# Kernel optimization log

Hardware: AMD Instinct MI355X
Metric: run time of the kernel (lower is better)

## Reference

```python
"""Two consecutive layers of a hybrid causal decoder trunk (mLSTM + retention | HGRN2, each followed by a causal ConvFFN), run for a prompt group and a sample group sharing the same weights.

Layer 0 (even): RMSNorm -> one combined input projection -> [mLSTM head group | retention head group] -> concat -> one output projection -> residual; RMSNorm -> ConvFFN -> residual.
Layer 1 (odd):  RMSNorm -> HGRN2 (combined q/f/i/g projection) -> output projection -> residual; RMSNorm -> ConvFFN -> residual.
Final RMSNorm. 16 learned meta tokens are prepended to prompt sequences (positions 0..15) and dropped from y_prompt.

Inputs:
  x_prompt       (BATCH, SEQ, D_MODEL)
  x_sample       (DEC_BATCH, DEC_SEQ, D_MODEL)   positions PAST_LEN .. PAST_LEN+DEC_SEQ-1
  state_mlstm_C  (N_EVEN, DEC_BATCH, H_A, DK_A, DV_A)  stabilised matrix memory, stored k-major (sum_s w_s k_s v_s^T)
  state_mlstm_n  (N_EVEN, DEC_BATCH, H_A, DK_A)        stabilised normaliser
  state_mlstm_m  (N_EVEN, DEC_BATCH, H_A)              running-max stabiliser
  state_ret_S    (N_EVEN, DEC_BATCH, H_B, DK_B, DV_B)  retention state
  state_hgrn_S   (N_ODD, DEC_BATCH, H_C, DK_C, DV_C)   HGRN2 expanded state
  state_ffn_conv (DEPTH, DEC_BATCH, CONV_W-1, D_FF)    last up-projected rows of the ConvFFN conv branch
  then all weights.
Returns the tuple
  (y_prompt (BATCH, SEQ, D_MODEL), y_sample (DEC_BATCH, DEC_SEQ, D_MODEL),
   mlstm_C_prompt (N_EVEN, BATCH, H_A, DK_A, DV_A), mlstm_C_sample (N_EVEN, DEC_BATCH, H_A, DK_A, DV_A),
   mlstm_n_prompt (N_EVEN, BATCH, H_A, DK_A),       mlstm_n_sample (N_EVEN, DEC_BATCH, H_A, DK_A),
   mlstm_m_prompt (N_EVEN, BATCH, H_A),             mlstm_m_sample (N_EVEN, DEC_BATCH, H_A),
   ret_S_prompt (N_EVEN, BATCH, H_B, DK_B, DV_B),   ret_S_sample (N_EVEN, DEC_BATCH, H_B, DK_B, DV_B),
   hgrn_S_prompt (N_ODD, BATCH, H_C, DK_C, DV_C),   hgrn_S_sample (N_ODD, DEC_BATCH, H_C, DK_C, DV_C),
   ffn_conv_prompt (DEPTH, BATCH, CONV_W-1, D_FF),  ffn_conv_sample (DEPTH, DEC_BATCH, CONV_W-1, D_FF))
"""
import jax, jax.numpy as jnp
from jax import lax

D_MODEL = 1024
BATCH = 8
SEQ = 2048
DEPTH = 2
DEC_BATCH = 128
DEC_SEQ = 8
PAST_LEN = 16384

N_META = 16
N_EVEN = (DEPTH + 1) // 2
N_ODD = DEPTH // 2
H_A = 4
DK_A = D_MODEL // (2 * H_A)
DV_A = D_MODEL // (2 * H_A)
H_B = 4
DK_B = D_MODEL // (2 * H_B)
DV_B = D_MODEL // (2 * H_B)
DK_C = 128
H_C = D_MODEL // DK_C
DV_C = D_MODEL // H_C
D_FF = 2816
CONV_W = 3
CHUNK_A = 128
CHUNK_B = 128
CHUNK_C = 32
ROPE_BASE = 10000.0
EPS = 1e-6
F_BIAS_LO = 3.0
F_BIAS_HI = 6.0
AB_SIZES = (H_A * DK_A, H_A * DK_A, H_A * DV_A, H_A * DV_A, H_A, H_A, H_B * DK_B, H_B * DK_B, H_B * DV_B, H_B * DV_B)
C_SIZES = (H_C * DK_C, H_C * DK_C, H_C * DV_C, H_C * DV_C)
MIX_AB = H_A * DV_A + H_B * DV_B


def split_cols(z, sizes):
    out, start = [], 0
    for s in sizes:
        out.append(z[..., start:start + s])
        start += s
    return out


def rms_norm(x, gain):
    xf = x.astype(jnp.float32)
    y = xf * lax.rsqrt(jnp.mean(xf * xf, axis=-1, keepdims=True) + EPS)
    return (y * gain.astype(jnp.float32)).astype(x.dtype)


def head_layer_norm(h, gain):
    mu = jnp.mean(h, axis=-1, keepdims=True)
    c = h - mu
    y = c * lax.rsqrt(jnp.mean(c * c, axis=-1, keepdims=True) + EPS)
    return y.reshape(h.shape[:2] + (-1,)) * gain.astype(jnp.float32)


def head_rms_norm(h, gain):
    y = h * lax.rsqrt(jnp.mean(h * h, axis=-1, keepdims=True) + EPS)
    return y.reshape(h.shape[:2] + (-1,)) * gain.astype(jnp.float32)


def rotary(x, pos):
    half = x.shape[-1] // 2
    inv = 1.0 / (ROPE_BASE ** jnp.linspace(0.0, 1.0, half, dtype=jnp.float32))
    ang = pos[:, None] * inv[None, :]
    cos = jnp.cos(ang)[None, :, None, :]
    sin = jnp.sin(ang)[None, :, None, :]
    x1, x2 = x[..., :half], x[..., half:]
    return jnp.concatenate([x1 * cos - x2 * sin, x2 * cos + x1 * sin], axis=-1)


def run_blocks(step, state, xs, chunk, prompt):
    if not prompt:
        return step(state, *xs)
    state, y_meta = step(state, *(a[:, :N_META] for a in xs))

    def to_chunks(a):
        a = a[:, N_META:]
        bsz, t = a.shape[:2]
        return jnp.moveaxis(a.reshape((bsz, t // chunk, chunk) + a.shape[2:]), 1, 0)

    state, ys = lax.scan(lambda s, c: step(s, *c), state, tuple(to_chunks(a) for a in xs))
    ys = jnp.moveaxis(ys, 0, 1)
    ys = ys.reshape((ys.shape[0], ys.shape[1] * ys.shape[2]) + ys.shape[3:])
    return state, jnp.concatenate([y_meta, ys], axis=1)


def mlstm_block(state, q, k, v, li, lf):
    c0, n0, m0 = state
    L = q.shape[1]
    causal = jnp.tril(jnp.ones((L, L), dtype=bool))
    b = jnp.cumsum(lf, axis=1)
    log_d = b[:, :, None, :] - b[:, None, :, :] + li[:, None, :, :]
    log_d = jnp.where(causal[None, :, :, None], log_d, -jnp.inf)
    log_inter = b + m0[:, None, :]
    m = jnp.maximum(log_inter, jnp.max(log_d, axis=2))
    d = jnp.exp(log_d - m[:, :, None, :])
    inter = jnp.exp(log_inter - m)
    s = jnp.einsum('bthd,bshd->btsh', q, k) * d
    num = jnp.einsum('btsh,bshv->bthv', s, v) + inter[..., None] * jnp.einsum('bthd,bhdv->bthv', q, c0)
    den = jnp.sum(s, axis=2) + inter * jnp.einsum('bthd,bhd->bth', q, n0)
    h = num / jnp.maximum(jnp.abs(den), jnp.exp(-m))[..., None]
    m_new = m[:, -1]
    w = jnp.exp(li + b[:, -1:, :] - b - m_new[:, None, :])
    carry = jnp.exp(log_inter[:, -1] - m_new)
    c_new = carry[..., None, None] * c0 + jnp.einsum('bsh,bshd,bshv->bhdv', w, k, v)
    n_new = carry[..., None] * n0 + jnp.einsum('bsh,bshd->bhd', w, k)
    return (c_new, n_new, m_new), h


def retention_block(s0, q, k, v, log_gamma):
    L = q.shape[1]
    idx = jnp.arange(L, dtype=jnp.float32)
    causal = idx[:, None] >= idx[None, :]
    rel = jnp.where(causal, idx[:, None] - idx[None, :], 0.0)
    decay = jnp.where(causal[..., None], jnp.exp(rel[..., None] * log_gamma), 0.0)
    s = jnp.einsum('bthd,bshd->btsh', q, k) * decay[None]
    inner = jnp.exp((idx + 1.0)[:, None] * log_gamma)
    o = jnp.einsum('btsh,bshv->bthv', s, v) + jnp.einsum('bthd,bhdv->bthv', q, s0) * inner[None, :, :, None]
    tail = jnp.exp((L - 1.0 - idx)[:, None] * log_gamma)
    s_new = jnp.exp(L * log_gamma)[None, :, None, None] * s0 + jnp.einsum('bshd,bshv,sh->bhdv', k, v, tail)
    return s_new, o


def hgrn_block(s0, q, k, v, log_f):
    L = q.shape[1]
    causal = jnp.tril(jnp.ones((L, L), dtype=bool))
    b = jnp.cumsum(log_f, axis=1)
    diff = b[:, :, None] - b[:, None, :]
    decay = jnp.exp(jnp.where(causal[None, :, :, None, None], diff, -jnp.inf))
    a = jnp.einsum('bthc,bshc,btshc->btsh', q, k, decay)
    o = jnp.einsum('btsh,bshv->bthv', a, v) + jnp.einsum('bthc,bhcv->bthv', q * jnp.exp(b), s0)
    b_last = b[:, -1]
    s_new = jnp.exp(b_last)[..., None] * s0 + jnp.einsum('bshc,bshv->bhcv', k * jnp.exp(b_last[:, None] - b), v)
    return s_new, o


def ab_mixer(xn, pos, prompt, w_in, b_i, b_f, g_a, g_b, w_out, state_a, state_b):
    bsz, t = xn.shape[:2]
    q_a, k_a, v_a, o_a, i_a, f_a, q_b, k_b, v_b, g_gate = split_cols(xn @ w_in, AB_SIZES)
    heads = lambda a, h: a.astype(jnp.float32).reshape(bsz, t, h, -1)
    li = i_a.astype(jnp.float32) + b_i.astype(jnp.float32)
    lf = jax.nn.log_sigmoid(f_a.astype(jnp.float32) + b_f.astype(jnp.float32))
    xs_a = (heads(q_a, H_A), heads(k_a, H_A) * DK_A ** -0.5, heads(v_a, H_A), li, lf)
    state_a, h_a = run_blocks(mlstm_block, state_a, xs_a, CHUNK_A, prompt)
    h_a = jax.nn.sigmoid(o_a.astype(jnp.float32)) * head_layer_norm(h_a, g_a)
    log_gamma = jnp.log1p(-jnp.exp2(-5.0 - jnp.arange(H_B, dtype=jnp.float32)))
    ret_step = lambda s, q, k, v: retention_block(s, q, k, v, log_gamma)
    xs_b = (rotary(heads(q_b, H_B), pos), rotary(heads(k_b, H_B), pos) * DK_B ** -0.5, heads(v_b, H_B))
    state_b, h_b = run_blocks(ret_step, state_b, xs_b, CHUNK_B, prompt)
    h_b = jax.nn.silu(g_gate.astype(jnp.float32)) * head_layer_norm(h_b, g_b)
    mixed = jnp.concatenate([h_a, h_b], axis=-1).astype(xn.dtype)
    return mixed @ w_out, state_a, state_b


def hgrn_lower_bound(lb_logits, layer):
    p = jax.nn.softmax(lb_logits.astype(jnp.float32), axis=0)
    return jnp.cumsum(p, axis=0)[layer] - p[0]


def hgrn_mixer(xn, prompt, w_in, lb, gain, w_out, s0):
    bsz, t = xn.shape[:2]
    q, f, i, g = split_cols(xn @ w_in, C_SIZES)
    f = f.astype(jnp.float32)
    log_f = jnp.log(lb + (1.0 - lb) * jax.nn.sigmoid(f))
    k = (1.0 - lb) * jax.nn.sigmoid(-f)
    heads = lambda a, h: a.astype(jnp.float32).reshape(bsz, t, h, -1)
    xs = (heads(q, H_C), heads(k, H_C), heads(i, H_C), heads(log_f, H_C))
    s_new, o = run_blocks(hgrn_block, s0, xs, CHUNK_C, prompt)
    o = head_rms_norm(o, gain) * jax.nn.silu(g.astype(jnp.float32))
    return o.astype(xn.dtype) @ w_out, s_new


def conv_ffn(xn, w_in, conv_w, conv_b, w_out, buf):
    t = xn.shape[1]
    u, gate = jnp.split(xn @ w_in, 2, axis=-1)
    padded = jnp.concatenate([buf.astype(u.dtype), u], axis=1)
    cw = conv_w.astype(jnp.float32)
    conv = conv_b.astype(jnp.float32) + sum(padded[:, j:j + t].astype(jnp.float32) * cw[j] for j in range(CONV_W))
    h = (jax.nn.silu(conv) * gate.astype(jnp.float32)).astype(xn.dtype)
    return h @ w_out, padded[:, t:]


def trunk(x, pos, prompt, st_c, st_n, st_m, st_r, st_s, st_conv,
          norm_mix, w_in_ab, b_igate, b_fgate, gn_mlstm, gn_ret, w_out_ab,
          lb_logits, w_in_c, gn_hgrn, w_out_c,
          norm_ffn, w_ffn_in, conv_w, conv_b, w_ffn_out, norm_final):
    f32 = jnp.float32
    new_c, new_n, new_m, new_r, new_s, new_conv = [], [], [], [], [], []
    for layer in range(DEPTH):
        j = layer // 2
        xn = rms_norm(x, norm_mix[layer])
        if layer % 2 == 0:
            out, (c, n, m), r = ab_mixer(xn, pos, prompt, w_in_ab[j], b_igate[j], b_fgate[j], gn_mlstm[j], gn_ret[j], w_out_ab[j],
                                         (st_c[j].astype(f32), st_n[j].astype(f32), st_m[j].astype(f32)), st_r[j].astype(f32))
            new_c.append(c)
            new_n.append(n)
            new_m.append(m)
            new_r.append(r)
        else:
            lb = hgrn_lower_bound(lb_logits, layer)
            out, s = hgrn_mixer(xn, prompt, w_in_c[j], lb, gn_hgrn[j], w_out_c[j], st_s[j].astype(f32))
            new_s.append(s)
        x = x + out.astype(x.dtype)
        h, buf = conv_ffn(rms_norm(x, norm_ffn[layer]), w_ffn_in[layer], conv_w[layer], conv_b[layer], w_ffn_out[layer], st_conv[layer])
        x = x + h.astype(x.dtype)
        new_conv.append(buf)
    y = rms_norm(x, norm_final)
    return y, jnp.stack(new_c), jnp.stack(new_n), jnp.stack(new_m), jnp.stack(new_r), jnp.stack(new_s), jnp.stack(new_conv)


def setup_inputs(seed: int = 0) -> dict:
    key = jax.random.key(seed)
    ks = jax.random.split(key, 32)
    nrm = lambda k, shape, scale: scale * jax.random.normal(k, shape, jnp.float32)
    ab_width = sum(AB_SIZES)
    c_width = sum(C_SIZES)
    return {
        'x_prompt': nrm(ks[0], (BATCH, SEQ, D_MODEL), 1.0),
        'x_sample': nrm(ks[1], (DEC_BATCH, DEC_SEQ, D_MODEL), 1.0),
        'state_mlstm_C': nrm(ks[2], (N_EVEN, DEC_BATCH, H_A, DK_A, DV_A), 0.1),
        'state_mlstm_n': nrm(ks[3], (N_EVEN, DEC_BATCH, H_A, DK_A), 0.1),
        'state_mlstm_m': nrm(ks[4], (N_EVEN, DEC_BATCH, H_A), 1.0),
        'state_ret_S': nrm(ks[5], (N_EVEN, DEC_BATCH, H_B, DK_B, DV_B), 0.5),
        'state_hgrn_S': nrm(ks[6], (N_ODD, DEC_BATCH, H_C, DK_C, DV_C), 0.5),
        'state_ffn_conv': nrm(ks[7], (DEPTH, DEC_BATCH, CONV_W - 1, D_FF), 1.0),
        'meta_tokens': nrm(ks[8], (N_META, D_MODEL), 1.0),
        'norm_mix': 1.0 + nrm(ks[9], (DEPTH, D_MODEL), 0.02),
        'w_in_ab': nrm(ks[10], (N_EVEN, D_MODEL, ab_width), D_MODEL ** -0.5),
        'b_igate': nrm(ks[11], (N_EVEN, H_A), 0.1),
        'b_fgate': jnp.linspace(F_BIAS_LO, F_BIAS_HI, H_A, dtype=jnp.float32)[None, :] + nrm(ks[12], (N_EVEN, H_A), 0.1),
        'gn_mlstm': 1.0 + nrm(ks[13], (N_EVEN, H_A * DV_A), 0.02),
        'gn_ret': 1.0 + nrm(ks[14], (N_EVEN, H_B * DV_B), 0.02),
        'w_out_ab': nrm(ks[15], (N_EVEN, MIX_AB, D_MODEL), MIX_AB ** -0.5),
        'lb_logits': nrm(ks[16], (DEPTH, H_C * DK_C), 1.0),
        'w_in_c': nrm(ks[17], (N_ODD, D_MODEL, c_width), D_MODEL ** -0.5),
        'gn_hgrn': 1.0 + nrm(ks[18], (N_ODD, H_C * DV_C), 0.02),
        'w_out_c': nrm(ks[19], (N_ODD, H_C * DV_C, D_MODEL), (H_C * DV_C) ** -0.5),
        'norm_ffn': 1.0 + nrm(ks[20], (DEPTH, D_MODEL), 0.02),
        'w_ffn_in': nrm(ks[21], (DEPTH, D_MODEL, 2 * D_FF), D_MODEL ** -0.5),
        'conv_w': nrm(ks[22], (DEPTH, CONV_W, D_FF), CONV_W ** -0.5),
        'conv_b': nrm(ks[23], (DEPTH, D_FF), 0.02),
        'w_ffn_out': nrm(ks[24], (DEPTH, D_FF, D_MODEL), D_FF ** -0.5),
        'norm_final': 1.0 + nrm(ks[25], (D_MODEL,), 0.02),
    }


def reference(x_prompt, x_sample, state_mlstm_C, state_mlstm_n, state_mlstm_m, state_ret_S, state_hgrn_S, state_ffn_conv,
              meta_tokens, norm_mix, w_in_ab, b_igate, b_fgate, gn_mlstm, gn_ret, w_out_ab,
              lb_logits, w_in_c, gn_hgrn, w_out_c, norm_ffn, w_ffn_in, conv_w, conv_b, w_ffn_out, norm_final):
    f32 = jnp.float32
    bp = x_prompt.shape[0]
    meta = jnp.broadcast_to(meta_tokens.astype(x_prompt.dtype)[None], (bp, N_META, D_MODEL))
    xp = jnp.concatenate([meta, x_prompt], axis=1)
    pos_p = jnp.arange(xp.shape[1], dtype=f32)
    pos_s = PAST_LEN + jnp.arange(x_sample.shape[1], dtype=f32)

    yp, cp, n_p, mp, rp, sp, convp = trunk(
        xp, pos_p, True,
        jnp.zeros((N_EVEN, bp, H_A, DK_A, DV_A), f32), jnp.zeros((N_EVEN, bp, H_A, DK_A), f32),
        jnp.zeros((N_EVEN, bp, H_A), f32), jnp.zeros((N_EVEN, bp, H_B, DK_B, DV_B), f32),
        jnp.zeros((N_ODD, bp, H_C, DK_C, DV_C), f32), jnp.zeros((DEPTH, bp, CONV_W - 1, D_FF), x_prompt.dtype),
        norm_mix, w_in_ab, b_igate, b_fgate, gn_mlstm, gn_ret, w_out_ab,
        lb_logits, w_in_c, gn_hgrn, w_out_c, norm_ffn, w_ffn_in, conv_w, conv_b, w_ffn_out, norm_final)

    ys, cs, n_s, ms, rs, ss, convs = trunk(
        x_sample, pos_s, False,
        state_mlstm_C, state_mlstm_n, state_mlstm_m, state_ret_S, state_hgrn_S, state_ffn_conv,
        norm_mix, w_in_ab, b_igate, b_fgate, gn_mlstm, gn_ret, w_out_ab,
        lb_logits, w_in_c, gn_hgrn, w_out_c, norm_ffn, w_ffn_in, conv_w, conv_b, w_ffn_out, norm_final)

    y_prompt = yp[:, N_META:]
    return (y_prompt, ys,
            cp.astype(state_mlstm_C.dtype), cs.astype(state_mlstm_C.dtype),
            n_p.astype(state_mlstm_n.dtype), n_s.astype(state_mlstm_n.dtype),
            mp.astype(state_mlstm_m.dtype), ms.astype(state_mlstm_m.dtype),
            rp.astype(state_ret_S.dtype), rs.astype(state_ret_S.dtype),
            sp.astype(state_hgrn_S.dtype), ss.astype(state_hgrn_S.dtype),
            convp.astype(state_ffn_conv.dtype), convs.astype(state_ffn_conv.dtype))
```

## Files before the change

kernel.hip:

```cpp
#include <hip/hip_runtime.h>
#include <hip/hip_cooperative_groups.h>
#include <cstdio>
#include <cstdint>
namespace cg = cooperative_groups;
#define MK_N_LAUNCHES 1
namespace pg8 {
#define PG8_LAS __attribute__((address_space(3)))
typedef unsigned short bf16_t;
typedef short bf16x8 __attribute__((ext_vector_type(8)));
typedef float f32x4 __attribute__((ext_vector_type(4)));
typedef unsigned u32x4 __attribute__((ext_vector_type(4)));
typedef unsigned u32x2 __attribute__((ext_vector_type(2)));
constexpr int BM = 256, BK = 64, HALF = 128, HTB = HALF * BK * 2  , STAGE_BYTES = 8 * HTB, NXCD = 8, WGM = 8;

__host__ __device__ __forceinline__ int lds_byte(int r, int c) { const int st = (r >> 4) * 2 + (c >> 5), rr = r & 15, cc = c & 31, ob = rr * 64 + cc * 2; return st * 1024 + (ob ^ (((ob >> 9) & 1) << 5)); }
__host__ __device__ __forceinline__ void stage_rc(int b, int& R, int& C) { const int st = b / 1024, sb = b % 1024, swz = sb ^ (((sb >> 9) & 1) << 5); R = (st >> 1) * 16 + swz / 64; C = (st & 1) * 32 + (swz % 64) / 2; }
__host__ __device__ __forceinline__ int perm32(int rho) { const int n = rho >> 4, i = rho & 15; return 8 * (i >> 2) + 4 * n + (i & 3); }

struct Unit { int pm, pn; };
struct Gemm { const bf16_t* A; const bf16_t* Bt; int M, N, K; };

struct StaticOrder {
    int nM, nN, nwg, G, c;
    __host__ __device__ void init(int M, int N, int G_, int c_) { nM = M / BM; nN = N / BM; nwg = nM * nN; G = G_; c = c_; }
    __host__ __device__ bool next(int i, Unit& u) const {
        const long L = (long)i * G + c; if (L >= nwg) return false;
        int wgid = (int)L; { const int q = nwg / NXCD, r = nwg % NXCD, xcd = wgid % NXCD, off = wgid / NXCD; wgid = (xcd < r ? xcd * (q + 1) : r * (q + 1) + (xcd - r) * q) + off; }
        const int nig = WGM * nN, gid = wgid / nig, fm = gid * WGM, gsz = (nM - fm) < WGM ? (nM - fm) : WGM;
        u.pm = fm + ((wgid % nig) % gsz); u.pn = (wgid % nig) / gsz; return true;
    }
    __device__ __forceinline__ void a_ready(const Unit&) const {}
    __device__ __forceinline__ void done(const Unit&) const {}
};

__device__ __forceinline__ unsigned cvt_pk_bf16(float lo, float hi) { unsigned r; asm volatile("v_cvt_pk_bf16_f32 %0, %1, %2" : "=v"(r) : "v"(lo), "v"(hi)); return r; }

__device__ __forceinline__ float row_rs(const float* ssq, int row, int fq) {
    const f32x4 a = *(const f32x4*)(ssq + (size_t)row * 16 + 4 * fq);
    float s = (a[0] + a[1]) + (a[2] + a[3]); s += __shfl_xor(s, 16); s += __shfl_xor(s, 32);
    return __builtin_amdgcn_rsqf(s * (1.0f / 1024.0f) + 1e-6f);
}
struct EpiBf16 {
    static constexpr bool PERM = true, AFTER_DRAIN = false;
    bf16_t* O; int ldc; const float* ssq;
    __device__ __forceinline__ void operator()(f32x4 (&acc)[2][2][4][2], const Unit& u, int wr, int wc, int fr, int fq) const {
        const int row0 = u.pm * BM + wr * 64 + fr; const int col0 = u.pn * BM + wc * 32 + 8 * fq;
        float rsv[2][4];
#pragma unroll
        for (int ai = 0; ai < 2; ++ai)
#pragma unroll
            for (int m = 0; m < 4; ++m) rsv[ai][m] = ssq ? row_rs(ssq, row0 + ai * HALF + m * 16, fq) : 1.0f;
#pragma unroll
        for (int ai = 0; ai < 2; ++ai)
#pragma unroll
            for (int m = 0; m < 4; ++m) { const int row = row0 + ai * HALF + m * 16; bf16_t* rowp = O + (size_t)row * ldc + col0;
                const float rs = rsv[ai][m];
#pragma unroll
                for (int bj = 0; bj < 2; ++bj) { const f32x4 v0 = acc[ai][bj][m][0] * rs, v1 = acc[ai][bj][m][1] * rs;
                    u32x4 w; w.x = cvt_pk_bf16(v0[0], v0[1]); w.y = cvt_pk_bf16(v0[2], v0[3]); w.z = cvt_pk_bf16(v1[0], v1[1]); w.w = cvt_pk_bf16(v1[2], v1[3]);
                    *(u32x4*)(rowp + bj * HALF) = w; } }
    }
};

struct EpiResid {
    static constexpr bool PERM = true, AFTER_DRAIN = false;
    float* X0; float* X1; int pm_split; int ldc; bf16_t* XG; const float* gain; float* ssq;
    __device__ __forceinline__ void operator()(f32x4 (&acc)[2][2][4][2], const Unit& u, int wr, int wc, int fr, int fq) const {
        float* C = (u.pm < pm_split) ? X0 : X1;
        const int row0 = u.pm * BM + wr * 64 + fr, col0 = u.pn * BM + wc * 32 + 8 * fq;
        f32x4 gv[2][2];
#pragma unroll
        for (int bj = 0; bj < 2; ++bj)
#pragma unroll
            for (int n = 0; n < 2; ++n) gv[bj][n] = XG ? *(const f32x4*)(gain + col0 + bj * HALF + 4 * n) : (f32x4){0.f, 0.f, 0.f, 0.f};
#pragma unroll
        for (int ai = 0; ai < 2; ++ai)
#pragma unroll
            for (int mp = 0; mp < 2; ++mp) {
                f32x4 t[2][2][2];
#pragma unroll
                for (int mm = 0; mm < 2; ++mm) { const float* rowp = C + (size_t)(row0 + ai * HALF + (2 * mp + mm) * 16) * ldc + col0;
#pragma unroll
                    for (int bj = 0; bj < 2; ++bj)
#pragma unroll
                        for (int n = 0; n < 2; ++n) t[mm][bj][n] = *(const f32x4*)(rowp + bj * HALF + 4 * n); }
#pragma unroll
                for (int mm = 0; mm < 2; ++mm) { const int m = 2 * mp + mm; const int row = row0 + ai * HALF + m * 16; float* rowp = C + (size_t)row * ldc + col0; float sq = 0.f;
#pragma unroll
                    for (int bj = 0; bj < 2; ++bj) { f32x4 v[2];
#pragma unroll
                        for (int n = 0; n < 2; ++n) { v[n] = t[mm][bj][n] + acc[ai][bj][m][n]; *(f32x4*)(rowp + bj * HALF + 4 * n) = v[n];
                            sq += (v[n][0] * v[n][0] + v[n][1] * v[n][1]) + (v[n][2] * v[n][2] + v[n][3] * v[n][3]); }
                        if (XG) { const f32x4 y0 = v[0] * gv[bj][0], y1 = v[1] * gv[bj][1]; u32x4 w; w.x = cvt_pk_bf16(y0[0], y0[1]); w.y = cvt_pk_bf16(y0[2], y0[3]); w.z = cvt_pk_bf16(y1[0], y1[1]); w.w = cvt_pk_bf16(y1[2], y1[3]);
                            *(u32x4*)(XG + (size_t)row * ldc + col0 + bj * HALF) = w; } }
                    if (XG) { sq += __shfl_xor(sq, 16); sq += __shfl_xor(sq, 32); if (fq == 0) ssq[(size_t)row * 16 + u.pn * 4 + wc] = sq; } }
                asm volatile("" ::: "memory"); }
    }
};

template <class Epi, class Sched, bool APERM>
__device__ __forceinline__ void gemm_phase(PG8_LAS unsigned char* lds, const Gemm g, const Sched& S, const Epi& E) {
    int tid_ = threadIdx.x; asm volatile("" : "+v"(tid_));
    const int tid = tid_, wid = __builtin_amdgcn_readfirstlane(tid >> 6), lane = tid & 63, wr = wid >> 2, wc = wid & 3, fr = lane & 15, fq = lane >> 4;
    const int K = g.K, nt = K / BK;
    unsigned voffA[2], voffB[2];
#pragma unroll
    for (int i = 0; i < 2; ++i) { int R, C; stage_rc(tid * 16 + i * 8192, R, C); const int Rb = Epi::PERM ? ((R & ~31) + perm32(R & 31)) : R;
        const int Ra = APERM ? (128 * (R >> 6) + 8 * (R & 15) + ((R >> 4) & 3)) : R;
        voffA[i] = (unsigned)(Ra * K + C) * 2u; voffB[i] = (unsigned)(Rb * K + C) * 2u; }
    const size_t kstep = (size_t)(BK * 2);
    const size_t hstep = (size_t)HALF * K * 2;
    const size_t hstepA = APERM ? (size_t)4 * K * 2 : hstep;
    const size_t tstep = 2 * hstep;
    const unsigned ldsw = (unsigned)wid * 1024u;
    const int aoff = lds_byte(wr * 64 + fr, fq * 8), boff = lds_byte(wc * 32 + fr, fq * 8);
#define PG8_SA(b, h) (((b) * 2 + (h)) * HTB)
#define PG8_SB(b, h) ((4 + (b) * 2 + (h)) * HTB)
#define PG8_STAGE(bufoff, gbase, voff) do { _Pragma("unroll") for (int _i = 0; _i < 2; ++_i) \
        __builtin_amdgcn_global_load_lds((const unsigned*)((const char*)(gbase) + (voff)[_i]), (PG8_LAS unsigned*)(lds + (bufoff) + ldsw + _i * 8192), 16, 0, 0); } while (0)
#define PG8_LDA(dst, b, h) do { _Pragma("unroll") for (int m = 0; m < 4; ++m) _Pragma("unroll") for (int k = 0; k < 2; ++k) dst[m][k] = *(const PG8_LAS bf16x8*)(lds + PG8_SA(b, h) + aoff + m * 2048 + k * 1024); } while (0)
#define PG8_LDB(dst, b, h) do { _Pragma("unroll") for (int n = 0; n < 2; ++n) _Pragma("unroll") for (int k = 0; k < 2; ++k) dst[n][k] = *(const PG8_LAS bf16x8*)(lds + PG8_SB(b, h) + boff + n * 2048 + k * 1024); } while (0)
#define PG8_MMA(ai, bj, At, Bt) do { __builtin_amdgcn_s_setprio(1); _Pragma("unroll") for (int m = 0; m < 4; ++m) _Pragma("unroll") for (int n = 0; n < 2; ++n) _Pragma("unroll") for (int k = 0; k < 2; ++k) \
        acc[ai][bj][m][n] = __builtin_amdgcn_mfma_f32_16x16x32_bf16(Bt[n][k], At[m][k], acc[ai][bj][m][n], 0, 0, 0); __builtin_amdgcn_s_setprio(0); } while (0)
#define PG8_WAIT_V(n) asm volatile("s_waitcnt vmcnt(" #n ")" ::: "memory")
#define PG8_WAIT_L(n) asm volatile("s_waitcnt lgkmcnt(" #n ")" ::: "memory")
#define PG8_BAR __builtin_amdgcn_s_barrier()
#define PG8_SCHED __builtin_amdgcn_sched_barrier(0)
    Unit cur, nxt; int ui = 0;
    if (!S.next(0, cur)) return;
    f32x4 acc[2][2][4][2];
#pragma unroll
    for (int a = 0; a < 2; ++a)
#pragma unroll
        for (int b = 0; b < 2; ++b)
#pragma unroll
            for (int m = 0; m < 4; ++m)
#pragma unroll
                for (int n = 0; n < 2; ++n) acc[a][b][m][n] = (f32x4){0.f, 0.f, 0.f, 0.f};
    bf16x8 At[4][2], B0[2][2], B1[2][2];
    const char* cA = (const char*)g.A + (size_t)cur.pm * tstep; const char* cB = (const char*)g.Bt + (size_t)cur.pn * tstep;
    S.a_ready(cur);
    PG8_STAGE(PG8_SB(0, 0), cB, voffB); PG8_STAGE(PG8_SB(0, 1), cB + hstep, voffB); PG8_STAGE(PG8_SA(0, 0), cA, voffA); PG8_STAGE(PG8_SA(0, 1), cA + hstepA, voffA);
    if (wr == 1) PG8_BAR;
    PG8_WAIT_V(2); PG8_BAR;
    PG8_STAGE(PG8_SB(1, 0), cB + kstep, voffB); PG8_STAGE(PG8_SA(1, 0), cA + kstep, voffA); PG8_STAGE(PG8_SB(1, 1), cB + hstep + kstep, voffB);
    PG8_WAIT_V(6); PG8_BAR;
    for (;;) {
        const bool has_next = S.next(ui + 1, nxt);
        const char* nA = has_next ? (const char*)g.A + (size_t)nxt.pm * tstep : cA; const char* nB = has_next ? (const char*)g.Bt + (size_t)nxt.pn * tstep : cB;
        for (int t = 0; t < nt; t += 2) {
            const bool last = (t == nt - 2);
            const char* a1 = cA + (size_t)(t + 1) * kstep;
            const char* a2 = last ? nA : cA + (size_t)(t + 2) * kstep; const char* b2 = last ? nB : cB + (size_t)(t + 2) * kstep;
            const char* a3 = a2 + kstep; const char* b3 = b2 + kstep;
            if (last && has_next) S.a_ready(nxt);
            PG8_LDB(B0, 0, 0); PG8_LDB(B1, 0, 1); PG8_SCHED; PG8_LDA(At, 0, 0); PG8_STAGE(PG8_SA(1, 1), a1 + hstepA, voffA);
            PG8_WAIT_V(8); PG8_WAIT_L(0); PG8_BAR; PG8_MMA(0, 0, At, B0); PG8_MMA(0, 1, At, B1); PG8_BAR; PG8_SCHED;
            PG8_LDA(At, 0, 1); PG8_STAGE(PG8_SB(0, 0), b2, voffB); PG8_STAGE(PG8_SB(0, 1), b2 + hstep, voffB); PG8_STAGE(PG8_SA(0, 0), a2, voffA);
            PG8_WAIT_V(8); PG8_WAIT_L(0); PG8_BAR; PG8_MMA(1, 0, At, B0); PG8_MMA(1, 1, At, B1); PG8_BAR; PG8_SCHED;
            PG8_LDB(B0, 1, 0); PG8_LDB(B1, 1, 1); PG8_SCHED; PG8_LDA(At, 1, 0); PG8_STAGE(PG8_SA(0, 1), a2 + hstepA, voffA);
            PG8_WAIT_V(8); PG8_WAIT_L(0); PG8_BAR; PG8_MMA(0, 0, At, B0); PG8_MMA(0, 1, At, B1); PG8_BAR; PG8_SCHED;
            PG8_LDA(At, 1, 1); PG8_STAGE(PG8_SB(1, 0), b3, voffB); PG8_STAGE(PG8_SB(1, 1), b3 + hstep, voffB); PG8_STAGE(PG8_SA(1, 0), a3, voffA);
            PG8_WAIT_V(8); PG8_WAIT_L(0); PG8_BAR; PG8_MMA(1, 0, At, B0); PG8_MMA(1, 1, At, B1); PG8_BAR; PG8_SCHED;
        }
        if (wr == 0) PG8_BAR;
        E(acc, cur, wr, wc, fr, fq); S.done(cur);
        if (!has_next) break;
#pragma unroll
        for (int a = 0; a < 2; ++a)
#pragma unroll
            for (int b = 0; b < 2; ++b)
#pragma unroll
                for (int m = 0; m < 4; ++m)
#pragma unroll
                    for (int n = 0; n < 2; ++n) acc[a][b][m][n] = (f32x4){0.f, 0.f, 0.f, 0.f};
        cur = nxt; cA = nA; cB = nB; ++ui;
        if (wr == 1) PG8_BAR;
    }
    PG8_WAIT_V(0);
    PG8_BAR;
#undef PG8_SA
#undef PG8_SB
#undef PG8_STAGE
#undef PG8_LDA
#undef PG8_LDB
#undef PG8_MMA
#undef PG8_WAIT_V
#undef PG8_WAIT_L
#undef PG8_BAR
#undef PG8_SCHED
}
}
constexpr int DM = 1024;
constexpr int ROW_S = 16384;
constexpr int ROW_M = 17408;
constexpr int NREAL = 17424;
constexpr int MPAD = 17664;
constexpr int PM_META = 68;
constexpr int NAB = 4096, NCC = 4096, DFF = 2816, NFF = 5632, ABW = 4104;
constexpr int NGRP = 138, GRP_META = 136;
constexpr float EPS = 1e-6f;
constexpr float KSCALE = 0.08838834764831845f;

constexpr size_t O_YP = 0, O_YS = 16777216, O_CP = 17825792, O_CS = 18350080, O_NP = 26738688, O_NS = 26742784, O_MP = 26808320, O_MS = 26808352,
                 O_RP = 26808864, O_RS = 27333152, O_HP = 35721760, O_HS = 36770336, O_FP = 53547552, O_FS = 53637664, O_END = 55079456;

constexpr size_t MiB = 1u << 20;
constexpr size_t WS_CTL = 0, CTL_ZERO_BYTES = 1 * MiB;
constexpr size_t WS_WAB = 1 * MiB, WS_WOAB = 9 * MiB, WS_WC = 11 * MiB, WS_WOC = 19 * MiB, WS_WF1 = 21 * MiB  , WS_WF2 = 43 * MiB  ;
constexpr size_t WS_XN = 54 * MiB;
constexpr size_t WS_Z = 89 * MiB;
constexpr size_t WS_XM = 227 * MiB;
constexpr size_t WS_G = 228 * MiB;
constexpr size_t WS_SBL = 229 * MiB;
constexpr size_t WS_SBF = 233 * MiB;
constexpr size_t WS_ROT = 240 * MiB;
constexpr size_t WS_XG = 242 * MiB;
constexpr size_t WS_SSQ = 277 * MiB;
constexpr size_t WS_END = 279 * MiB;
static_assert(WS_XN + (size_t)MPAD * DM * 2 <= WS_Z && WS_Z + (size_t)MPAD * 4096 * 2 <= WS_XM && WS_SBL + (size_t)NGRP * 2 * DFF * 4 <= WS_SBF && WS_SBF + (size_t)NGRP * 4 * DFF * 4 <= WS_END, "ws map");

constexpr int LDS_BYTES = 147456;
constexpr int NWAVES = 8;

#define GAS __attribute__((address_space(1)))
#define LAS __attribute__((address_space(3)))
typedef unsigned short bf16;
typedef float f32x4 __attribute__((ext_vector_type(4)));
typedef unsigned u32x2 __attribute__((ext_vector_type(2)));
typedef unsigned u32x4 __attribute__((ext_vector_type(4)));
#define LDS_WAIT() asm volatile("s_waitcnt lgkmcnt(0)" ::: "memory")

__device__ __forceinline__ unsigned f2bf(float f) { unsigned u = __builtin_bit_cast(unsigned, f); return (u + 0x7fffu + ((u >> 16) & 1u)) >> 16; }
__device__ __forceinline__ unsigned pk2(float lo, float hi) { return f2bf(lo) | (f2bf(hi) << 16); }
__device__ __forceinline__ float bf2f(unsigned short b) { return __builtin_bit_cast(float, ((unsigned)b) << 16); }
__device__ __forceinline__ float bflo(unsigned w) { return __builtin_bit_cast(float, w << 16); }
__device__ __forceinline__ float bfhi(unsigned w) { return __builtin_bit_cast(float, w & 0xffff0000u); }
__device__ __forceinline__ f32x4 ld_bf4(const bf16* p) { const u32x2 w = *(const u32x2*)p; return (f32x4){bflo(w.x), bfhi(w.x), bflo(w.y), bfhi(w.y)}; }
__device__ __forceinline__ float wave_sum(float v) {
#pragma unroll
    for (int o = 1; o < 64; o <<= 1) v += __shfl_xor(v, o);
    return v;
}
__device__ __forceinline__ float half_sum(float v) {
#pragma unroll
    for (int o = 1; o < 32; o <<= 1) v += __shfl_xor(v, o);
    return v;
}
__device__ __forceinline__ float sigmoidf_(float x) { return 1.f / (1.f + __expf(-x)); }
__device__ __forceinline__ float siluf_(float x) { return x / (1.f + __expf(-x)); }
__device__ __forceinline__ float logsigmoidf_(float x) { return fminf(x, 0.f) - log1pf(__expf(-fabsf(x))); }

struct Args { const float* in[26]; float* out; unsigned char* ws; int ph_lo, ph_hi; };

struct Frame {
    LAS unsigned char* lds;
    int tid, lane, wave, G, gw, NGW;
    const float* const* in; float* out; unsigned char* ws;
};
#define F_X0(F) ((F).out)
#define F_X1(F) ((float*)((F).ws + WS_XM) - (size_t)ROW_M * DM)
#define F_XN(F) ((bf16*)((F).ws + WS_XN))
#define F_XG(F) ((bf16*)((F).ws + WS_XG))
#define F_SSQ(F) ((float*)((F).ws + WS_SSQ))
#define F_Z(F) ((bf16*)((F).ws + WS_Z))
#define F_GT(F) ((float*)((F).ws + WS_G))
#define F_SBL(F) ((float*)((F).ws + WS_SBL))
#define F_SBF(F) ((float*)((F).ws + WS_SBF))
__device__ __forceinline__ float* xrow(const Frame& F, int r) { return (r < ROW_M ? F_X0(F) : F_X1(F)) + (size_t)r * DM; }

__device__ __forceinline__ void p0_transpose_item(const float* W, int K, int Nsrc, int n0src, bf16* WT, int dstrow0, LAS float* scr, int kb, int lane) {
    const int k0 = 64 * kb;
#pragma unroll 8
    for (int i = 0; i < 32; ++i) { const int kk = 2 * i + (lane >> 5); scr[kk * 33 + (lane & 31)] = W[(size_t)(k0 + kk) * Nsrc + n0src + (lane & 31)]; }
    LDS_WAIT(); asm volatile("" ::: "memory");
    const int c = lane & 7;
#pragma unroll
    for (int j = 0; j < 4; ++j) { const int n = (lane >> 3) + 8 * j; const LAS float* s = scr + (8 * c) * 33 + n;
        u32x4 o; o.x = pk2(s[0 * 33], s[1 * 33]); o.y = pk2(s[2 * 33], s[3 * 33]); o.z = pk2(s[4 * 33], s[5 * 33]); o.w = pk2(s[6 * 33], s[7 * 33]);
        *(u32x4*)(WT + (size_t)(dstrow0 + n) * K + k0 + 8 * c) = o; }
    LDS_WAIT(); asm volatile("" ::: "memory");
}

__device__ __forceinline__ void p0_weights(Frame& F) {
    LAS float* scr = (LAS float*)(F.lds + F.wave * 16384);
    constexpr int I_AB = 16 * 128, I_O = 16 * 32, I_C = 16 * 128, I_F1 = 16 * 176, I_F2 = 44 * 32;
    constexpr int NIT = I_AB + I_O + I_C + I_O + 2 * I_F1 + 2 * I_F2;
    for (int it = F.gw; it < NIT; it += F.NGW) {
        int r = it;
        if (r < I_AB) { const int kb = r / 128, nb = r % 128; p0_transpose_item(F.in[10], 1024, ABW, nb < 64 ? 32 * nb : 32 * nb + 8, (bf16*)(F.ws + WS_WAB), 32 * nb, scr, kb, F.lane); continue; } r -= I_AB;
        if (r < I_O) { const int kb = r / 32, nb = r % 32; p0_transpose_item(F.in[15], 1024, 1024, 32 * nb, (bf16*)(F.ws + WS_WOAB), 32 * nb, scr, kb, F.lane); continue; } r -= I_O;
        if (r < I_C) { const int kb = r / 128, nb = r % 128; p0_transpose_item(F.in[17], 1024, 4096, 32 * nb, (bf16*)(F.ws + WS_WC), 32 * nb, scr, kb, F.lane); continue; } r -= I_C;
        if (r < I_O) { const int kb = r / 32, nb = r % 32; p0_transpose_item(F.in[19], 1024, 1024, 32 * nb, (bf16*)(F.ws + WS_WOC), 32 * nb, scr, kb, F.lane); continue; } r -= I_O;
        if (r < 2 * I_F1) { const int l = r / I_F1; r -= l * I_F1; const int kb = r / 176, nb = r % 176; const int c = 32 * nb;
            const int ch = c < DFF ? c : c - DFF; const int dst = 256 * (ch / 128) + (c < DFF ? 0 : 128) + (ch % 128);
            p0_transpose_item(F.in[21] + (size_t)l * 1024 * NFF, 1024, NFF, c, (bf16*)(F.ws + WS_WF1) + (size_t)l * NFF * 1024, dst, scr, kb, F.lane); continue; } r -= 2 * I_F1;
        { const int l = r / I_F2; r -= l * I_F2; const int kb = r / 32, nb = r % 32;
            p0_transpose_item(F.in[24] + (size_t)l * DFF * 1024, DFF, 1024, 32 * nb, (bf16*)(F.ws + WS_WF2) + (size_t)l * 1024 * DFF, 32 * nb, scr, kb, F.lane); }
    }
}

__device__ __forceinline__ void p0_rows(Frame& F) {
    LAS float* wg = (LAS float*)F.lds;
    for (int i = F.tid; i < 8192; i += NWAVES * 64) { const int k = i >> 3, c = i & 7; wg[c * 1024 + k] = F.in[10][(size_t)k * ABW + 2048 + c]; }
    __syncthreads();
    const float* gain = F.in[9];
    for (int r = F.gw; r < MPAD; r += F.NGW) {
        const float* src = nullptr;
        if (r < ROW_S) src = F.in[0] + (size_t)r * DM; else if (r < ROW_M) src = F.in[1] + (size_t)(r - ROW_S) * DM; else if (r < NREAL) src = F.in[8] + (size_t)(r - ROW_M) * DM;
        f32x4 v[4]; float ss = 0.f;
#pragma unroll
        for (int j = 0; j < 4; ++j) { v[j] = src ? *(const f32x4*)(src + 4 * F.lane + 256 * j) : (f32x4){0.f, 0.f, 0.f, 0.f}; ss += (v[j].x * v[j].x + v[j].y * v[j].y) + (v[j].z * v[j].z + v[j].w * v[j].w); }
        const float rs = rsqrtf(wave_sum(ss) * (1.f / DM) + EPS);
        float* xr = xrow(F, r); bf16* xn = F_XG(F) + (size_t)r * DM;
        float ga[8];
#pragma unroll
        for (int c = 0; c < 8; ++c) ga[c] = 0.f;
#pragma unroll
        for (int j = 0; j < 4; ++j) {
            *(f32x4*)(xr + 4 * F.lane + 256 * j) = v[j];
            const f32x4 gn = *(const f32x4*)(gain + 4 * F.lane + 256 * j);
            const f32x4 y = v[j] * rs * gn;
            u32x2 w; w.x = pk2(y.x, y.y); w.y = pk2(y.z, y.w);
            *(u32x2*)(xn + 4 * F.lane + 256 * j) = w;
#pragma unroll
            for (int c = 0; c < 8; ++c) { const f32x4 wv = *(const LAS f32x4*)(wg + c * 1024 + 4 * F.lane + 256 * j); ga[c] += (y.x * wv.x + y.y * wv.y) + (y.z * wv.z + y.w * wv.w); }
        }
#pragma unroll
        for (int c = 0; c < 8; ++c) ga[c] = wave_sum(ga[c]);
        if (F.lane == 0) { *(f32x4*)(F_GT(F) + (size_t)r * 8) = (f32x4){ga[0], ga[1], ga[2], ga[3]}; *(f32x4*)(F_GT(F) + (size_t)r * 8 + 4) = (f32x4){ga[4], ga[5], ga[6], ga[7]}; }
    }
}

__device__ __forceinline__ void rms_final(Frame& F, const float* gain) {
    for (int r = F.gw; r < ROW_M; r += F.NGW) {
        float* xr = F_X0(F) + (size_t)r * DM; f32x4 v[4]; float ss = 0.f;
#pragma unroll
        for (int j = 0; j < 4; ++j) { v[j] = *(const f32x4*)(xr + 4 * F.lane + 256 * j); ss += (v[j].x * v[j].x + v[j].y * v[j].y) + (v[j].z * v[j].z + v[j].w * v[j].w); }
        const float rs = rsqrtf(wave_sum(ss) * (1.f / DM) + EPS);
#pragma unroll
        for (int j = 0; j < 4; ++j) { const f32x4 gn = *(const f32x4*)(gain + 4 * F.lane + 256 * j); *(f32x4*)(xr + 4 * F.lane + 256 * j) = v[j] * rs * gn; }
    }
}

struct EpiFfn {
    static constexpr bool PERM = true, AFTER_DRAIN = false;
    bf16* H; const float* cw; const float* cb; const float* cst; float* cso; float* sbl; float* sbf; const float* ssq;
    __device__ __forceinline__ void operator()(f32x4 (&acc)[2][2][4][2], const pg8::Unit& u, int wr, int wc, int fr, int fq) const {
        const int ch0 = 128 * u.pn + 32 * wc + 8 * fq;
        const int tok0 = 256 * u.pm + 128 * wr + 8 * fr;
        const int grp = 2 * u.pm + wr;
        const bool samp = (u.pm >= 64 && u.pm < PM_META), meta = (u.pm == PM_META);
        const int sb = 32 * (u.pm - 64) + 16 * wr + fr;
        const bool defer = (!samp && !meta && fr == 0);
        const bool lastlane = meta ? (wr == 0 && fr == 1) : (!samp && fr == 15);
#pragma unroll
        for (int k = 0; k < 8; ++k) { const float rs = pg8::row_rs(ssq, tok0 + k, fq);
#pragma unroll
            for (int bj = 0; bj < 2; ++bj)
#pragma unroll
                for (int n = 0; n < 2; ++n) acc[k >> 2][bj][k & 3][n] = acc[k >> 2][bj][k & 3][n] * rs; }
#pragma unroll
        for (int n = 0; n < 2; ++n) {
            const int c4 = ch0 + 4 * n;
            const f32x4 w0 = *(const f32x4*)(cw + c4), w1 = *(const f32x4*)(cw + DFF + c4), w2 = *(const f32x4*)(cw + 2 * DFF + c4), bb = *(const f32x4*)(cb + c4);
            f32x4 p6, p7;
#pragma unroll
            for (int e = 0; e < 4; ++e) { p6[e] = __shfl_up(acc[1][0][2][n][e], 1, 16); p7[e] = __shfl_up(acc[1][0][3][n][e], 1, 16); }
            if (samp) { p6 = *(const f32x4*)(cst + (size_t)(sb * 2 + 0) * DFF + c4); p7 = *(const f32x4*)(cst + (size_t)(sb * 2 + 1) * DFF + c4); }
            if (meta && wr == 0 && fr == 0) { p6 = (f32x4){0.f, 0.f, 0.f, 0.f}; p7 = p6; }
#pragma unroll
            for (int k = 0; k < 8; ++k) {
                const f32x4 uk = acc[k >> 2][0][k & 3][n], gk = acc[k >> 2][1][k & 3][n];
                const f32x4 um1 = (k >= 1) ? acc[(k - 1 < 0 ? 0 : k - 1) >> 2][0][(k - 1 < 0 ? 0 : k - 1) & 3][n] : p7;
                const f32x4 um2 = (k >= 2) ? acc[(k - 2 < 0 ? 0 : k - 2) >> 2][0][(k - 2 < 0 ? 0 : k - 2) & 3][n] : (k == 1 ? p7 : p6);
                const f32x4 cv = bb + w0 * um2 + w1 * um1 + w2 * uk;
                f32x4 hv;
#pragma unroll
                for (int e = 0; e < 4; ++e) hv[e] = siluf_(cv[e]) * gk[e];
                if (defer && k < 2) {
                    *(f32x4*)(sbf + (size_t)((grp * 2 + k) * 2 + 0) * DFF + c4) = uk;
                    *(f32x4*)(sbf + (size_t)((grp * 2 + k) * 2 + 1) * DFF + c4) = gk;
                } else {
                    u32x2 w; w.x = pg8::cvt_pk_bf16(hv[0], hv[1]); w.y = pg8::cvt_pk_bf16(hv[2], hv[3]);
                    *(u32x2*)(H + (size_t)(tok0 + k) * DFF + c4) = w;
                }
            }
            if (lastlane) { *(f32x4*)(sbl + (size_t)(grp * 2 + 0) * DFF + c4) = acc[1][0][2][n]; *(f32x4*)(sbl + (size_t)(grp * 2 + 1) * DFF + c4) = acc[1][0][3][n]; }
            if (samp) { *(f32x4*)(cso + (size_t)(sb * 2 + 0) * DFF + c4) = acc[1][0][2][n]; *(f32x4*)(cso + (size_t)(sb * 2 + 1) * DFF + c4) = acc[1][0][3][n]; }
        }
    }
};

__device__ __forceinline__ void ffn_fixup(Frame& F, int layer) {
    const float* cw = F.in[22] + (size_t)layer * 3 * DFF; const float* cb = F.in[23] + (size_t)layer * DFF;
    bf16* H = F_Z(F);
    const int gt = blockIdx.x * (NWAVES * 64) + F.tid, NT = F.G * NWAVES * 64;
    for (int i = gt; i < 128 * DFF; i += NT) {
        const int grp = i / DFF, ch = i - grp * DFF;
        const int r0 = 128 * grp;
        const int pg = (r0 % 2048 == 0) ? GRP_META : grp - 1;
        const float um2 = F_SBL(F)[(size_t)(pg * 2 + 0) * DFF + ch], um1 = F_SBL(F)[(size_t)(pg * 2 + 1) * DFF + ch];
        const float u0 = F_SBF(F)[(size_t)((grp * 2 + 0) * 2 + 0) * DFF + ch], g0 = F_SBF(F)[(size_t)((grp * 2 + 0) * 2 + 1) * DFF + ch];
        const float u1 = F_SBF(F)[(size_t)((grp * 2 + 1) * 2 + 0) * DFF + ch], g1 = F_SBF(F)[(size_t)((grp * 2 + 1) * 2 + 1) * DFF + ch];
        const float w0 = cw[ch], w1 = cw[DFF + ch], w2 = cw[2 * DFF + ch], bb = cb[ch];
        const float c0 = bb + w0 * um2 + w1 * um1 + w2 * u0, c1 = bb + w0 * um1 + w1 * u0 + w2 * u1;
        H[(size_t)r0 * DFF + ch] = (bf16)f2bf(siluf_(c0) * g0);
        H[(size_t)(r0 + 1) * DFF + ch] = (bf16)f2bf(siluf_(c1) * g1);
    }
    float* fo = F.out + O_FP + (size_t)layer * 8 * 2 * DFF;
    for (int i = gt; i < 8 * 2 * DFF; i += NT) {
        const int b = i / (2 * DFF), rem = i - b * 2 * DFF, j = rem / DFF, ch = rem - j * DFF;
        const int grp = 2 * (8 * b + 7) + 1;
        fo[i] = F_SBL(F)[(size_t)(grp * 2 + j) * DFF + ch];
    }
}
typedef short bf16x8 __attribute__((ext_vector_type(8)));
typedef short v4i16_t __attribute__((ext_vector_type(4)));
constexpr int MX_PITCH = 272;
constexpr int MX_Q = 0, MX_K = 17408, MX_KH = 34816, MX_V = 52224, MX_GD = 69632  , MX_SC = 71680  , MX_OB = 74752  , MX_RP = 108544  , MX_DI = 110592  , MX_GN = 110848  , MX_LB = 111360  , MX_END = 111872;
constexpr int MX_OP = 132;
constexpr float LNKS = -2.4260151319598084f;
static_assert(MX_END <= 139264, "mixer LDS map");

__device__ __forceinline__ bf16x8 mk8(unsigned a, unsigned b, unsigned c, unsigned d) { const u32x4 v = {a, b, c, d}; return __builtin_bit_cast(bf16x8, v); }
__device__ __forceinline__ u32x2 tr16(const LAS unsigned char* p) { return __builtin_bit_cast(u32x2, __builtin_amdgcn_ds_read_tr16_b64_v4i16((LAS v4i16_t*)p)); }
__device__ __forceinline__ unsigned pkbf(float lo, float hi) { return pg8::cvt_pk_bf16(lo, hi); }
#define MFMA16(a, b, c) __builtin_amdgcn_mfma_f32_16x16x32_bf16((a), (b), (c), 0, 0, 0)
template <int CTRL> __device__ __forceinline__ float dppf(float ident, float x) { return __builtin_bit_cast(float, __builtin_amdgcn_update_dpp(__builtin_bit_cast(int, ident), __builtin_bit_cast(int, x), CTRL, 0xf, 0xf, false)); }
__device__ __forceinline__ float row_prefix_sum(float x) { x += dppf<0x111>(0.f, x); x += dppf<0x112>(0.f, x); x += dppf<0x114>(0.f, x); x += dppf<0x118>(0.f, x); return x; }
__device__ __forceinline__ float row_prefix_max(float x) { x = fmaxf(x, dppf<0x111>(-3e38f, x)); x = fmaxf(x, dppf<0x112>(-3e38f, x)); x = fmaxf(x, dppf<0x114>(-3e38f, x)); x = fmaxf(x, dppf<0x118>(-3e38f, x)); return x; }
__device__ __forceinline__ float row_prefix_prod(float x) { x *= dppf<0x111>(1.f, x); x *= dppf<0x112>(1.f, x); x *= dppf<0x114>(1.f, x); x *= dppf<0x118>(1.f, x); return x; }
__device__ __forceinline__ float row_suffix_prod(float x) { x *= dppf<0x101>(1.f, x); x *= dppf<0x102>(1.f, x); x *= dppf<0x104>(1.f, x); x *= dppf<0x108>(1.f, x); return x; }
__device__ __forceinline__ float rdlane(float x, int l) { return __builtin_bit_cast(float, __builtin_amdgcn_readlane(__builtin_bit_cast(int, x), l)); }

constexpr int ROT_N = 2072;
__device__ __forceinline__ void p0_rotary(Frame& F, float* tab) {
    const int gt = blockIdx.x * (NWAVES * 64) + F.tid, NT = F.G * NWAVES * 64;
    for (int i = gt; i < ROT_N * 64; i += NT) {
        const int pi = i >> 6, fi = i & 63;
        const float pos = pi < 2064 ? (float)pi : (float)(16384 + pi - 2064);
        const float inv = 1.0f / powf(10000.0f, (float)fi * (1.0f / 63.0f));
        float sn, cs; sincosf(pos * inv, &sn, &cs);
        tab[2 * i] = cs; tab[2 * i + 1] = sn;
    }
}

#define MX_SC_PARAMS(scv, row0, ntok, nmc, pos0) do { if (prompt) { if ((scv) == 0) { row0 = ROW_M; ntok = 16; nmc = 1; pos0 = 0; } else { row0 = b * 2048 + ((scv) - 1) * 64; ntok = 64; nmc = 4; pos0 = 16 + ((scv) - 1) * 64; } } \
        else { row0 = ROW_S + 8 * b; ntok = 8; nmc = 1; pos0 = 2064; } } while (0)

template <int TYPE>
__device__ __forceinline__ void mix_sg_unit(Frame& F, int b, int h, bool prompt, const float* rot) {
    const int tid = F.tid, lane = F.lane, w = F.wave, r16 = lane & 15, q = lane >> 4;
    const int tk = tid >> 3, p = tid & 7;
    LAS unsigned char* L = F.lds;
    LAS float* OB = (LAS float*)(L + MX_OB); LAS float* RP = (LAS float*)(L + MX_RP); LAS float* DI = (LAS float*)(L + MX_DI);
    const bf16* Z = F_Z(F); bf16* MIX = F_XN(F);
    const int qcol = (TYPE == 0 ? 0 : 2048) + 128 * h, kcol = (TYPE == 0 ? 512 : 2560) + 128 * h, vcol = (TYPE == 0 ? 1024 : 3072) + 128 * h, gcol = (TYPE == 0 ? 1536 : 3584) + 128 * h, mcol = (TYPE == 0 ? 0 : 512) + 128 * h;
    f32x4 S[8]; f32x4 nacc = {0.f, 0.f, 0.f, 0.f}; float m0 = 0.f;
#pragma unroll
    for (int mt = 0; mt < 8; ++mt) S[mt] = (f32x4){0.f, 0.f, 0.f, 0.f};
    if (!prompt) {
        const float* Sin = (TYPE == 0 ? F.in[2] : F.in[5]) + (size_t)(b * 4 + h) * 16384;
#pragma unroll
        for (int mt = 0; mt < 8; ++mt)
#pragma unroll
            for (int r = 0; r < 4; ++r) S[mt][r] = Sin[(16 * mt + 4 * q + r) * 128 + 16 * w + r16];
        if (TYPE == 0) {
#pragma unroll
            for (int r = 0; r < 4; ++r) nacc[r] = F.in[3][(size_t)(b * 4 + h) * 128 + 16 * w + 4 * q + r];
            m0 = F.in[4][b * 4 + h];
        }
    }
    const float lgam = (TYPE == 1) ? log1pf(-exp2f(-5.f - (float)h)) : 0.f;
    const float bias_i = (TYPE == 0) ? F.in[11][h] : 0.f, bias_f = (TYPE == 0) ? F.in[12][h] : 0.f;
    LAS float* GN = (LAS float*)(L + MX_GN);
    if (tid < 128) GN[tid] = (TYPE == 0 ? F.in[13] : F.in[14])[128 * h + tid];
    const int nsc = prompt ? 33 : 1;
    u32x4 pa[6]; f32x4 pr[4]; float pli = 0.f, plf = 0.f; u32x4 pg[2];
    const u32x4 z4 = {0u, 0u, 0u, 0u};
#define SG_LOAD(scv) do { int row0_, ntok_, nmc_, pos0_; MX_SC_PARAMS(scv, row0_, ntok_, nmc_, pos0_); (void)nmc_; \
        const bool valid_ = tk < ntok_; const bf16* zr_ = Z + (size_t)(row0_ + (valid_ ? tk : 0)) * 4096; \
        _Pragma("unroll") for (int i_ = 0; i_ < 6; ++i_) pa[i_] = z4; \
        if (valid_) { pa[4] = *(const u32x4*)(zr_ + vcol + 16 * p); pa[5] = *(const u32x4*)(zr_ + vcol + 16 * p + 8); \
            if (TYPE == 0) { pa[0] = *(const u32x4*)(zr_ + qcol + 16 * p); pa[1] = *(const u32x4*)(zr_ + qcol + 16 * p + 8); pa[2] = *(const u32x4*)(zr_ + kcol + 16 * p); pa[3] = *(const u32x4*)(zr_ + kcol + 16 * p + 8); } \
            else { pa[0] = *(const u32x4*)(zr_ + qcol + 8 * p); pa[1] = *(const u32x4*)(zr_ + qcol + 64 + 8 * p); pa[2] = *(const u32x4*)(zr_ + kcol + 8 * p); pa[3] = *(const u32x4*)(zr_ + kcol + 64 + 8 * p); } } \
        if (TYPE == 1) { const float* tb_ = rot + ((size_t)(pos0_ + (valid_ ? tk : 0)) * 64 + 8 * p) * 2; _Pragma("unroll") for (int e_ = 0; e_ < 4; ++e_) pr[e_] = *(const f32x4*)(tb_ + 4 * e_); } \
        if (TYPE == 0 && w == 0) { const bool vt_ = lane < ntok_; const float* gp_ = F_GT(F) + (size_t)(row0_ + (vt_ ? lane : 0)) * 8; pli = gp_[h]; plf = gp_[4 + h]; } } while (0)
    SG_LOAD(0);
#pragma unroll 1
    for (int sc = 0; sc < nsc; ++sc) {
        int row0, ntok, nmc, pos0; MX_SC_PARAMS(sc, row0, ntok, nmc, pos0); (void)pos0;
        LAS float* SC = (LAS float*)(L + MX_SC) + (sc & 1) * 384;
        if (tk < 16 * nmc) {
            *(LAS u32x4*)(L + MX_V + tk * MX_PITCH + 32 * p) = pa[4]; *(LAS u32x4*)(L + MX_V + tk * MX_PITCH + 32 * p + 16) = pa[5];
            if (TYPE == 0) {
                *(LAS u32x4*)(L + MX_Q + tk * MX_PITCH + 32 * p) = pa[0]; *(LAS u32x4*)(L + MX_Q + tk * MX_PITCH + 32 * p + 16) = pa[1];
                *(LAS u32x4*)(L + MX_K + tk * MX_PITCH + 32 * p) = pa[2]; *(LAS u32x4*)(L + MX_K + tk * MX_PITCH + 32 * p + 16) = pa[3];
            } else {
                u32x4 q1, q2, k1, k2;
#pragma unroll
                for (int e2 = 0; e2 < 4; ++e2) {
                    const f32x4 cs = pr[e2];
                    { const float x1l = bflo(pa[0][e2]), x1h = bfhi(pa[0][e2]), x2l = bflo(pa[1][e2]), x2h = bfhi(pa[1][e2]);
                      q1[e2] = pkbf(x1l * cs[0] - x2l * cs[1], x1h * cs[2] - x2h * cs[3]); q2[e2] = pkbf(x2l * cs[0] + x1l * cs[1], x2h * cs[2] + x1h * cs[3]); }
                    { const float x1l = bflo(pa[2][e2]), x1h = bfhi(pa[2][e2]), x2l = bflo(pa[3][e2]), x2h = bfhi(pa[3][e2]);
                      k1[e2] = pkbf(x1l * cs[0] - x2l * cs[1], x1h * cs[2] - x2h * cs[3]); k2[e2] = pkbf(x2l * cs[0] + x1l * cs[1], x2h * cs[2] + x1h * cs[3]); }
                }
                *(LAS u32x4*)(L + MX_Q + tk * MX_PITCH + 16 * p) = q1; *(LAS u32x4*)(L + MX_Q + tk * MX_PITCH + 128 + 16 * p) = q2;
                *(LAS u32x4*)(L + MX_K + tk * MX_PITCH + 16 * p) = k1; *(LAS u32x4*)(L + MX_K + tk * MX_PITCH + 128 + 16 * p) = k2;
            }
        }
        if (w == 0) {
            const bool valid = lane < ntok;
            float li = -1e30f, lf = 0.f;
            if (TYPE == 0) { if (valid) { li = pli + bias_i; lf = logsigmoidf_(plf + bias_f); } } else { if (valid) { li = 0.f; lf = lgam; } }
            const float bb = row_prefix_sum(lf);
            const float y = li - bb;
            const float am = row_prefix_max(y);
            const float a = bb + am;
            const float B0 = rdlane(bb, 15), B1 = rdlane(bb, 31), B2 = rdlane(bb, 47), B3 = rdlane(bb, 63);
            float M1 = 0.f, M2 = 0.f, M3 = 0.f, M4 = 0.f;
            if (TYPE == 0) { const float A0 = rdlane(a, 15), A1 = rdlane(a, 31), A2 = rdlane(a, 47), A3 = rdlane(a, 63);
                M1 = fmaxf(B0 + m0, A0); M2 = fmaxf(B1 + M1, A1); M3 = fmaxf(B2 + M2, A2); M4 = fmaxf(B3 + M3, A3); }
            const float m0q = q == 0 ? m0 : q == 1 ? M1 : q == 2 ? M2 : M3;
            const float mnq = q == 0 ? M1 : q == 1 ? M2 : q == 2 ? M3 : M4;
            const float b15 = q == 0 ? B0 : q == 1 ? B1 : q == 2 ? B2 : B3;
            const float m = (TYPE == 0) ? fmaxf(bb + m0q, a) : 0.f;
            SC[lane] = bb - m; SC[64 + lane] = y + LNKS; SC[128 + lane] = __expf(bb + m0q - m);
            SC[192 + lane] = __expf(y + LNKS + b15 - mnq); SC[256 + lane] = __expf(-m);
            if (r16 == 0) SC[320 + q] = __expf(b15 + m0q - mnq);
            m0 = (nmc == 4) ? M4 : M1;
        }
        __syncthreads();
        if (sc + 1 < nsc) SG_LOAD(sc + 1);
        { const bool valid = tk < ntok; const bf16* zr = Z + (size_t)(row0 + (valid ? tk : 0)) * 4096 + gcol + 16 * p; pg[0] = *(const u32x4*)zr; pg[1] = *(const u32x4*)(zr + 8); }
#pragma unroll 1
        for (int mc = 0; mc < nmc; ++mc) {
            {
                const LAS unsigned char* Qb = L + MX_Q + 16 * mc * MX_PITCH; const LAS unsigned char* Kb = L + MX_K + 16 * mc * MX_PITCH; const LAS unsigned char* Vb = L + MX_V + 16 * mc * MX_PITCH;
                f32x4 g = {0.f, 0.f, 0.f, 0.f};
#pragma unroll
                for (int ks = 0; ks < 4; ++ks) {
                    const u32x2 ka = *(const LAS u32x2*)(Kb + r16 * MX_PITCH + (32 * ks + 4 * q) * 2), kb = *(const LAS u32x2*)(Kb + r16 * MX_PITCH + (32 * ks + 16 + 4 * q) * 2);
                    const u32x2 qa = *(const LAS u32x2*)(Qb + r16 * MX_PITCH + (32 * ks + 4 * q) * 2), qb = *(const LAS u32x2*)(Qb + r16 * MX_PITCH + (32 * ks + 16 + 4 * q) * 2);
                    g = MFMA16(mk8(ka.x, ka.y, kb.x, kb.y), mk8(qa.x, qa.y, qb.x, qb.y), g);
                }
                const float xi = SC[mc * 16 + r16]; const f32x4 y4 = *(const LAS f32x4*)(SC + 64 + mc * 16 + 4 * q);
                f32x4 P;
#pragma unroll
                for (int r = 0; r < 4; ++r) P[r] = (4 * q + r <= r16) ? g[r] * __expf(xi + y4[r]) : 0.f;
                if (TYPE == 0) { float ps = (P[0] + P[1]) + (P[2] + P[3]); ps += __shfl_xor(ps, 16); ps += __shfl_xor(ps, 32); if (w == 0 && q == 0) DI[16 * mc + r16] = ps; }
                const u32x2 vt = tr16(Vb + (4 * q + (r16 >> 2)) * MX_PITCH + (16 * w + 4 * (r16 & 3)) * 2);
                f32x4 o1 = {0.f, 0.f, 0.f, 0.f}; o1 = MFMA16(mk8(pkbf(P[0], P[1]), pkbf(P[2], P[3]), 0u, 0u), mk8(vt.x, vt.y, 0u, 0u), o1);
#pragma unroll
                for (int r = 0; r < 4; ++r) OB[(16 * mc + 4 * q + r) * MX_OP + 16 * w + r16] = o1[r];
            }
        }
#pragma unroll 1
        for (int mc = 0; mc < nmc; ++mc) {
            {
                const LAS unsigned char* Qb = L + MX_Q + 16 * mc * MX_PITCH; const LAS unsigned char* Kb = L + MX_K + 16 * mc * MX_PITCH;
                const u32x2 vt = tr16(L + MX_V + 16 * mc * MX_PITCH + (4 * q + (r16 >> 2)) * MX_PITCH + (16 * w + 4 * (r16 & 3)) * 2);
                f32x4 o2 = {0.f, 0.f, 0.f, 0.f};
#pragma unroll
                for (int ks = 0; ks < 4; ++ks) {
                    const u32x2 qa = *(const LAS u32x2*)(Qb + r16 * MX_PITCH + (32 * ks + 4 * q) * 2), qb = *(const LAS u32x2*)(Qb + r16 * MX_PITCH + (32 * ks + 16 + 4 * q) * 2);
                    const bf16x8 SB = mk8(pkbf(S[2 * ks][0], S[2 * ks][1]), pkbf(S[2 * ks][2], S[2 * ks][3]), pkbf(S[2 * ks + 1][0], S[2 * ks + 1][1]), pkbf(S[2 * ks + 1][2], S[2 * ks + 1][3]));
                    o2 = MFMA16(mk8(qa.x, qa.y, qb.x, qb.y), SB, o2);
                }
                const f32x4 in4 = *(const LAS f32x4*)(SC + 128 + mc * 16 + 4 * q);
#pragma unroll
                for (int r = 0; r < 4; ++r) { LAS float* op = OB + (16 * mc + 4 * q + r) * MX_OP + 16 * w + r16; *op = *op + in4[r] * o2[r]; }
                const f32x4 w4 = *(const LAS f32x4*)(SC + 192 + mc * 16 + 4 * q); const float carry = SC[320 + mc];
                if (TYPE == 0) {
                    const u32x2 qn = *(const LAS u32x2*)(Qb + r16 * MX_PITCH + (16 * w + 4 * q) * 2);
                    f32x4 rr = {0.f, 0.f, 0.f, 0.f}; rr = MFMA16(mk8(qn.x, qn.y, 0u, 0u), mk8(pkbf(nacc[0], nacc[1]), pkbf(nacc[2], nacc[3]), 0u, 0u), rr);
                    if (r16 == 0) {
#pragma unroll
                        for (int r = 0; r < 4; ++r) RP[w * 64 + 16 * mc + 4 * q + r] = rr[r]; }
                }
                const bf16x8 VH = mk8(pkbf(bflo(vt.x) * w4[0], bfhi(vt.x) * w4[1]), pkbf(bflo(vt.y) * w4[2], bfhi(vt.y) * w4[3]), 0u, 0u);
#pragma unroll
                for (int mt = 0; mt < 8; ++mt) {
                    const u32x2 kt = tr16(Kb + (4 * q + (r16 >> 2)) * MX_PITCH + (16 * mt + 4 * (r16 & 3)) * 2);
                    S[mt] = S[mt] * carry; S[mt] = MFMA16(mk8(kt.x, kt.y, 0u, 0u), VH, S[mt]);
                }
                if (TYPE == 0) {
                    const u32x2 kt = tr16(Kb + (4 * q + (r16 >> 2)) * MX_PITCH + (16 * w + 4 * (r16 & 3)) * 2);
                    nacc = nacc * carry; nacc = MFMA16(mk8(kt.x, kt.y, 0u, 0u), mk8(pkbf(w4[0], w4[1]), pkbf(w4[2], w4[3]), 0u, 0u), nacc);
                }
            }
        }
        __syncthreads();
        {
            const bool valid = tk < ntok; const int row = row0 + (valid ? tk : 0);
            f32x4 o[4];
#pragma unroll
            for (int c = 0; c < 4; ++c) o[c] = *(const LAS f32x4*)(OB + tk * MX_OP + 16 * p + 4 * c);
            if (tk >= 16 * nmc) {
#pragma unroll
                for (int c = 0; c < 4; ++c) o[c] = (f32x4){0.f, 0.f, 0.f, 0.f}; }
            if (TYPE == 0) {
                float rs = 0.f;
#pragma unroll
                for (int ww = 0; ww < 8; ++ww) rs += RP[ww * 64 + tk];
                const float den = DI[tk] + SC[128 + tk] * rs;
                float dn = fmaxf(fabsf(den), SC[256 + tk]); if (tk >= 16 * nmc) dn = 1.f;
                const float rd = 1.f / dn;
#pragma unroll
                for (int c = 0; c < 4; ++c) o[c] = o[c] * rd;
            }
            float sm = 0.f;
#pragma unroll
            for (int c = 0; c < 4; ++c) sm += (o[c].x + o[c].y) + (o[c].z + o[c].w);
            sm += __shfl_xor(sm, 1); sm += __shfl_xor(sm, 2); sm += __shfl_xor(sm, 4);
            const float mu = sm * (1.f / 128.f); float vs = 0.f;
#pragma unroll
            for (int c = 0; c < 4; ++c) { o[c] = o[c] - mu; vs += (o[c].x * o[c].x + o[c].y * o[c].y) + (o[c].z * o[c].z + o[c].w * o[c].w); }
            vs += __shfl_xor(vs, 1); vs += __shfl_xor(vs, 2); vs += __shfl_xor(vs, 4);
            const float rstd = rsqrtf(vs * (1.f / 128.f) + EPS);
            if (valid) {
                unsigned ow[8];
#pragma unroll
                for (int c = 0; c < 4; ++c) {
                    const unsigned ga = c < 2 ? pg[0][2 * c] : pg[1][2 * c - 4], gb = c < 2 ? pg[0][2 * c + 1] : pg[1][2 * c - 3];
                    f32x4 gt = {bflo(ga), bfhi(ga), bflo(gb), bfhi(gb)};
#pragma unroll
                    for (int e = 0; e < 4; ++e) gt[e] = (TYPE == 0) ? sigmoidf_(gt[e]) : siluf_(gt[e]);
                    const f32x4 r = o[c] * rstd * *(const LAS f32x4*)(GN + 16 * p + 4 * c) * gt;
                    ow[2 * c] = pkbf(r.x, r.y); ow[2 * c + 1] = pkbf(r.z, r.w);
                }
                bf16* mp = MIX + (size_t)row * DM + mcol + 16 * p;
                *(u32x4*)mp = (u32x4){ow[0], ow[1], ow[2], ow[3]}; *(u32x4*)(mp + 8) = (u32x4){ow[4], ow[5], ow[6], ow[7]};
            }
        }
    }
#undef SG_LOAD
    __syncthreads();
    {
        float* So = F.out + (TYPE == 0 ? (prompt ? O_CP : O_CS) : (prompt ? O_RP : O_RS)) + (size_t)(b * 4 + h) * 16384;
#pragma unroll
        for (int mt = 0; mt < 8; ++mt)
#pragma unroll
            for (int r = 0; r < 4; ++r) So[(16 * mt + 4 * q + r) * 128 + 16 * w + r16] = S[mt][r];
        if (TYPE == 0) {
            if (r16 == 0) { float* No = F.out + (prompt ? O_NP : O_NS) + (size_t)(b * 4 + h) * 128;
#pragma unroll
                for (int r = 0; r < 4; ++r) No[16 * w + 4 * q + r] = nacc[r]; }
            if (w == 0 && lane == 0) F.out[(prompt ? O_MP : O_MS) + b * 4 + h] = m0;
        }
    }
}

__device__ __forceinline__ void mix_hg_unit(Frame& F, int b, int h, bool prompt) {
    const int tid = F.tid, lane = F.lane, w = F.wave, r16 = lane & 15, q = lane >> 4;
    const int tk = tid >> 3, p = tid & 7;
    const int amc = w >> 1, app = q + 4 * (w & 1);
    LAS unsigned char* L = F.lds;
    LAS float* GD = (LAS float*)(L + MX_GD); LAS float* OB = (LAS float*)(L + MX_OB);
    const bf16* Z = F_Z(F); bf16* MIX = F_XN(F);
    f32x4 S[8];
#pragma unroll
    for (int mt = 0; mt < 8; ++mt) S[mt] = (f32x4){0.f, 0.f, 0.f, 0.f};
    if (!prompt) {
        const float* Sin = F.in[6] + (size_t)(b * 8 + h) * 16384;
#pragma unroll
        for (int mt = 0; mt < 8; ++mt)
#pragma unroll
            for (int r = 0; r < 4; ++r) S[mt][r] = Sin[(16 * mt + 4 * q + r) * 128 + 16 * w + r16];
    }
    LAS float* GN = (LAS float*)(L + MX_GN); LAS float* LB = (LAS float*)(L + MX_LB);
    if (tid < 128) { GN[tid] = F.in[18][128 * h + tid]; LB[tid] = sigmoidf_(F.in[16][1024 + 128 * h + tid] - F.in[16][128 * h + tid]); }
    __syncthreads();
    const int nsc = prompt ? 33 : 1;
    u32x4 pa[6]; u32x4 pg[2];
    const u32x4 z4 = {0u, 0u, 0u, 0u};
#define HG_LOAD(scv) do { int row0_, ntok_, nmc_, pos0_; MX_SC_PARAMS(scv, row0_, ntok_, nmc_, pos0_); (void)pos0_; \
        const int t_ = 16 * amc + r16; const bool valid_ = (amc < nmc_) && (t_ < ntok_); const bf16* zr_ = Z + (size_t)(row0_ + (valid_ ? t_ : 0)) * 4096 + 128 * h + 16 * app; \
        _Pragma("unroll") for (int i_ = 0; i_ < 6; ++i_) pa[i_] = z4; \
        if (valid_) { pa[0] = *(const u32x4*)zr_; pa[1] = *(const u32x4*)(zr_ + 8); pa[2] = *(const u32x4*)(zr_ + 1024); pa[3] = *(const u32x4*)(zr_ + 1032); pa[4] = *(const u32x4*)(zr_ + 2048); pa[5] = *(const u32x4*)(zr_ + 2056); } } while (0)
    HG_LOAD(0);
#pragma unroll 1
    for (int sc = 0; sc < nsc; ++sc) {
        int row0, ntok, nmc, pos0; MX_SC_PARAMS(sc, row0, ntok, nmc, pos0); (void)pos0;
        if (amc < nmc) {
            const bool valid = (16 * amc + r16) < ntok;
            unsigned wq[8], wk[8], wh[8]; float Aend[16]; float lbv[16];
#pragma unroll
            for (int c = 0; c < 4; ++c) { const f32x4 t4 = *(const LAS f32x4*)(LB + 16 * app + 4 * c); lbv[4 * c] = t4[0]; lbv[4 * c + 1] = t4[1]; lbv[4 * c + 2] = t4[2]; lbv[4 * c + 3] = t4[3]; }
#pragma unroll
            for (int e2 = 0; e2 < 8; ++e2) {
                const unsigned qw = e2 < 4 ? pa[0][e2] : pa[1][e2 - 4], fw = e2 < 4 ? pa[2][e2] : pa[3][e2 - 4];
                float qo[2], ko[2], ho[2];
#pragma unroll
                for (int hh = 0; hh < 2; ++hh) {
                    const int e = 2 * e2 + hh;
                    const float qv = hh ? bfhi(qw) : bflo(qw), fv = hh ? bfhi(fw) : bflo(fw);
                    const float sg = sigmoidf_(fv);
                    const float a = valid ? lbv[e] + (1.f - lbv[e]) * sg : 1.f;
                    const float kk = valid ? (1.f - lbv[e]) * (1.f - sg) : 0.f;
                    const float A = row_prefix_prod(a);
                    const float Sx = row_suffix_prod(a);
                    const float R = dppf<0x101>(1.f, Sx);
                    qo[hh] = qv * A; ko[hh] = kk * __builtin_amdgcn_rcpf(fmaxf(A, 1e-30f)); ho[hh] = kk * R; Aend[e] = A;
                }
                wq[e2] = pkbf(qo[0], qo[1]); wk[e2] = pkbf(ko[0], ko[1]); wh[e2] = pkbf(ho[0], ho[1]);
            }
            const int ro = (16 * amc + r16) * MX_PITCH + 32 * app;
            *(LAS u32x4*)(L + MX_Q + ro) = (u32x4){wq[0], wq[1], wq[2], wq[3]}; *(LAS u32x4*)(L + MX_Q + ro + 16) = (u32x4){wq[4], wq[5], wq[6], wq[7]};
            *(LAS u32x4*)(L + MX_K + ro) = (u32x4){wk[0], wk[1], wk[2], wk[3]}; *(LAS u32x4*)(L + MX_K + ro + 16) = (u32x4){wk[4], wk[5], wk[6], wk[7]};
            *(LAS u32x4*)(L + MX_KH + ro) = (u32x4){wh[0], wh[1], wh[2], wh[3]}; *(LAS u32x4*)(L + MX_KH + ro + 16) = (u32x4){wh[4], wh[5], wh[6], wh[7]};
            *(LAS u32x4*)(L + MX_V + ro) = pa[4]; *(LAS u32x4*)(L + MX_V + ro + 16) = pa[5];
            if (r16 == 15) {
#pragma unroll
                for (int c = 0; c < 4; ++c) *(LAS f32x4*)(GD + amc * 128 + 16 * app + 4 * c) = (f32x4){Aend[4 * c], Aend[4 * c + 1], Aend[4 * c + 2], Aend[4 * c + 3]}; }
        }
        __syncthreads();
        if (sc + 1 < nsc) HG_LOAD(sc + 1);
        { const bool valid = tk < ntok; const bf16* zr = Z + (size_t)(row0 + (valid ? tk : 0)) * 4096 + 3072 + 128 * h + 16 * p; pg[0] = *(const u32x4*)zr; pg[1] = *(const u32x4*)(zr + 8); }
#pragma unroll 1
        for (int mc = 0; mc < nmc; ++mc) {
            {
                const LAS unsigned char* Qb = L + MX_Q + 16 * mc * MX_PITCH; const LAS unsigned char* Kb = L + MX_K + 16 * mc * MX_PITCH; const LAS unsigned char* Vb = L + MX_V + 16 * mc * MX_PITCH;
                f32x4 g = {0.f, 0.f, 0.f, 0.f};
#pragma unroll
                for (int ks = 0; ks < 4; ++ks) {
                    const u32x2 ka = *(const LAS u32x2*)(Kb + r16 * MX_PITCH + (32 * ks + 4 * q) * 2), kb = *(const LAS u32x2*)(Kb + r16 * MX_PITCH + (32 * ks + 16 + 4 * q) * 2);
                    const u32x2 qa = *(const LAS u32x2*)(Qb + r16 * MX_PITCH + (32 * ks + 4 * q) * 2), qb = *(const LAS u32x2*)(Qb + r16 * MX_PITCH + (32 * ks + 16 + 4 * q) * 2);
                    g = MFMA16(mk8(ka.x, ka.y, kb.x, kb.y), mk8(qa.x, qa.y, qb.x, qb.y), g);
                }
                f32x4 P;
#pragma unroll
                for (int r = 0; r < 4; ++r) P[r] = (4 * q + r <= r16) ? g[r] : 0.f;
                const u32x2 vt = tr16(Vb + (4 * q + (r16 >> 2)) * MX_PITCH + (16 * w + 4 * (r16 & 3)) * 2);
                f32x4 o1 = {0.f, 0.f, 0.f, 0.f}; o1 = MFMA16(mk8(pkbf(P[0], P[1]), pkbf(P[2], P[3]), 0u, 0u), mk8(vt.x, vt.y, 0u, 0u), o1);
#pragma unroll
                for (int r = 0; r < 4; ++r) OB[(16 * mc + 4 * q + r) * MX_OP + 16 * w + r16] = o1[r];
            }
        }
#pragma unroll 1
        for (int mc = 0; mc < nmc; ++mc) {
            {
                const LAS unsigned char* Qb = L + MX_Q + 16 * mc * MX_PITCH; const LAS unsigned char* Hb = L + MX_KH + 16 * mc * MX_PITCH;
                const u32x2 vt = tr16(L + MX_V + 16 * mc * MX_PITCH + (4 * q + (r16 >> 2)) * MX_PITCH + (16 * w + 4 * (r16 & 3)) * 2);
                f32x4 oo;
#pragma unroll
                for (int r = 0; r < 4; ++r) oo[r] = OB[(16 * mc + 4 * q + r) * MX_OP + 16 * w + r16];
#pragma unroll
                for (int ks = 0; ks < 4; ++ks) {
                    const u32x2 qa = *(const LAS u32x2*)(Qb + r16 * MX_PITCH + (32 * ks + 4 * q) * 2), qb = *(const LAS u32x2*)(Qb + r16 * MX_PITCH + (32 * ks + 16 + 4 * q) * 2);
                    const bf16x8 SB = mk8(pkbf(S[2 * ks][0], S[2 * ks][1]), pkbf(S[2 * ks][2], S[2 * ks][3]), pkbf(S[2 * ks + 1][0], S[2 * ks + 1][1]), pkbf(S[2 * ks + 1][2], S[2 * ks + 1][3]));
                    oo = MFMA16(mk8(qa.x, qa.y, qb.x, qb.y), SB, oo);
                }
#pragma unroll
                for (int r = 0; r < 4; ++r) OB[(16 * mc + 4 * q + r) * MX_OP + 16 * w + r16] = oo[r];
                const bf16x8 VB = mk8(vt.x, vt.y, 0u, 0u);
#pragma unroll
                for (int mt = 0; mt < 8; ++mt) {
                    const f32x4 gd = *(const LAS f32x4*)(GD + mc * 128 + 16 * mt + 4 * q);
                    const u32x2 kt = tr16(Hb + (4 * q + (r16 >> 2)) * MX_PITCH + (16 * mt + 4 * (r16 & 3)) * 2);
                    S[mt] = S[mt] * gd; S[mt] = MFMA16(mk8(kt.x, kt.y, 0u, 0u), VB, S[mt]);
                }
            }
        }
        __syncthreads();
        {
            const bool valid = tk < ntok; const int row = row0 + (valid ? tk : 0);
            f32x4 o[4];
#pragma unroll
            for (int c = 0; c < 4; ++c) o[c] = *(const LAS f32x4*)(OB + tk * MX_OP + 16 * p + 4 * c);
            if (tk >= 16 * nmc) {
#pragma unroll
                for (int c = 0; c < 4; ++c) o[c] = (f32x4){0.f, 0.f, 0.f, 0.f}; }
            float vs = 0.f;
#pragma unroll
            for (int c = 0; c < 4; ++c) vs += (o[c].x * o[c].x + o[c].y * o[c].y) + (o[c].z * o[c].z + o[c].w * o[c].w);
            vs += __shfl_xor(vs, 1); vs += __shfl_xor(vs, 2); vs += __shfl_xor(vs, 4);
            const float rstd = rsqrtf(vs * (1.f / 128.f) + EPS);
            if (valid) {
                unsigned ow[8];
#pragma unroll
                for (int c = 0; c < 4; ++c) {
                    const unsigned ga = c < 2 ? pg[0][2 * c] : pg[1][2 * c - 4], gb = c < 2 ? pg[0][2 * c + 1] : pg[1][2 * c - 3];
                    f32x4 gt = {bflo(ga), bfhi(ga), bflo(gb), bfhi(gb)};
#pragma unroll
                    for (int e = 0; e < 4; ++e) gt[e] = siluf_(gt[e]);
                    const f32x4 r = o[c] * rstd * *(const LAS f32x4*)(GN + 16 * p + 4 * c) * gt;
                    ow[2 * c] = pkbf(r.x, r.y); ow[2 * c + 1] = pkbf(r.z, r.w);
                }
                bf16* mp = MIX + (size_t)row * DM + 128 * h + 16 * p;
                *(u32x4*)mp = (u32x4){ow[0], ow[1], ow[2], ow[3]}; *(u32x4*)(mp + 8) = (u32x4){ow[4], ow[5], ow[6], ow[7]};
            }
        }
    }
#undef HG_LOAD
    __syncthreads();
    {
        float* So = F.out + (prompt ? O_HP : O_HS) + (size_t)(b * 8 + h) * 16384;
#pragma unroll
        for (int mt = 0; mt < 8; ++mt)
#pragma unroll
            for (int r = 0; r < 4; ++r) So[(16 * mt + 4 * q + r) * 128 + 16 * w + r16] = S[mt][r];
    }
}

__device__ __forceinline__ void mixer_layer0(Frame& F) {
    constexpr int NU = 64 + 1024;
    const float* rot = (const float*)(F.ws + WS_ROT);
    int u0, ustep, uend;
    if (F.G > 128) { if (blockIdx.x < 64) { u0 = blockIdx.x; ustep = NU; uend = 64; } else { u0 = 64 + (blockIdx.x - 64); ustep = F.G - 64; uend = NU; } } else { u0 = blockIdx.x; ustep = F.G; uend = NU; }
#pragma unroll 1
    for (int u = u0; u < uend; u += ustep) {
        int ty, bh; const bool prompt = u < 64;
        if (prompt) { ty = u >> 5; bh = u & 31; } else { const int su = u - 64; ty = su >> 9; bh = su & 511; }
        if (ty == 0) mix_sg_unit<0>(F, bh >> 2, bh & 3, prompt, rot); else mix_sg_unit<1>(F, bh >> 2, bh & 3, prompt, rot);
    }
}
__device__ __forceinline__ void mixer_layer1(Frame& F) {
    constexpr int NU = 64 + 1024;
    int u0, ustep, uend;
    if (F.G > 128) { if (blockIdx.x < 64) { u0 = blockIdx.x; ustep = NU; uend = 64; } else { u0 = 64 + (blockIdx.x - 64); ustep = F.G - 64; uend = NU; } } else { u0 = blockIdx.x; ustep = F.G; uend = NU; }
#pragma unroll 1
    for (int u = u0; u < uend; u += ustep) {
        const bool prompt = u < 64; const int bh = prompt ? u : u - 64;
        mix_hg_unit(F, bh >> 3, bh & 7, prompt);
    }
}
constexpr int NPHASE = 14;
constexpr int LDSCTL_OFF = 139264;
#define RLX_AGENT __ATOMIC_RELAXED, __HIP_MEMORY_SCOPE_AGENT
#define XB_TMO      128
#define XB_XCNT(j)  (256  + 64 * (j))
#define XB_XSUB(j)  (1280 + 64 * (j))
#define XB_XGEN(j)  (2304 + 64 * (j))
#define XB_TOP      3328
#define XB_TOPGEN   3392
#define XCD_BAR_WORDS 3456
#define XB_SPIN_CAP (1u << 18)

__device__ __forceinline__ unsigned xb_ld(unsigned* p)              { return __hip_atomic_load(p, __ATOMIC_RELAXED, __HIP_MEMORY_SCOPE_AGENT); }
__device__ __forceinline__ unsigned xb_add(unsigned* p, unsigned v) { return __hip_atomic_fetch_add(p, v, __ATOMIC_RELAXED, __HIP_MEMORY_SCOPE_AGENT); }
__device__ __forceinline__ unsigned xb_xcc_id() { return (unsigned)__builtin_amdgcn_s_getreg((3 << 11) | 20) & 0xFu; }
#define XB_SPIN(cond, bar) do { unsigned _sp = 0; while (cond) { __builtin_amdgcn_s_sleep(1); \
    if ((++_sp & 255u) == 0u) { if (xb_ld(&(bar)[XB_TMO])) break; if (_sp > XB_SPIN_CAP) { atomicAdd(&(bar)[XB_TMO], 1u); break; } } } } while (0)

struct XcdBarrier {
    unsigned* bar; unsigned x;
    volatile LAS unsigned* st;
};

__device__ __forceinline__ XcdBarrier xcd_barrier_post(unsigned* bar, volatile LAS unsigned* st) {
    XcdBarrier b; b.bar = bar; b.x = xb_xcc_id(); b.st = st;
    if (threadIdx.x == 0) (void)xb_add(&bar[XB_XCNT(b.x)], 1u);
    return b;
}
__device__ __forceinline__ void xcd_barrier_complete(unsigned* bar, unsigned x, unsigned& nloc, unsigned& nx) {
    const unsigned G = gridDim.x * gridDim.y * gridDim.z;
    unsigned sum, cnt, mine, sp = 0u;
    for (;;) {
        sum = 0u; cnt = 0u; mine = 0u;
#pragma unroll
        for (unsigned j = 0; j < 16; ++j) { const unsigned c = xb_ld(&bar[XB_XCNT(j)]); sum += c; cnt += (c > 0u) ? 1u : 0u; mine = (j == x) ? c : mine; }
        if (sum == G) break;
        __builtin_amdgcn_s_sleep(1);
        if ((++sp & 255u) == 0u) { if (xb_ld(&bar[XB_TMO])) break; if (sp > XB_SPIN_CAP) { atomicAdd(&bar[XB_TMO], 1u); break; } }
    }
    nloc = mine > 0u ? mine : 1u; nx = cnt > 0u ? cnt : 1u;
}

__device__ __forceinline__ void xcd_barrier(const XcdBarrier& b) {
    asm volatile("s_waitcnt vmcnt(0)" ::: "memory");
    __syncthreads();
    if (threadIdx.x == 0) {
        unsigned* bar = b.bar;
        __builtin_amdgcn_s_waitcnt(0);
        unsigned nloc = b.st[0], nx = b.st[1];
        if (nloc == 0u) { xcd_barrier_complete(bar, b.x, nloc, nx); b.st[0] = nloc; b.st[1] = nx; }
        const unsigned old = xb_add(&bar[XB_XSUB(b.x)], 1u);
        const unsigned gen = old / nloc;
        if (old + 1u == (gen + 1u) * nloc) {
            __builtin_amdgcn_fence(__ATOMIC_RELEASE, "agent");
            asm volatile("s_waitcnt vmcnt(0)" ::: "memory");
            const unsigned og = xb_add(&bar[XB_TOP], 1u);
            const unsigned tg = og / nx;
            if (og + 1u == (tg + 1u) * nx) xb_add(&bar[XB_TOPGEN], 1u);
            else XB_SPIN(xb_ld(&bar[XB_TOPGEN]) == tg, bar);
            __builtin_amdgcn_fence(__ATOMIC_ACQUIRE, "agent");
            xb_add(&bar[XB_XGEN(b.x)], 1u);
            asm volatile("s_waitcnt vmcnt(0)" ::: "memory");
        } else {
            XB_SPIN(xb_ld(&bar[XB_XGEN(b.x)]) == gen, bar);
            __builtin_amdgcn_fence(__ATOMIC_ACQUIRE, "agent");
            asm volatile("s_waitcnt vmcnt(0)" ::: "memory");
        }
    }
    __syncthreads();
}

#ifndef MK_N_LAUNCHES
#define MK_N_LAUNCHES 1
#endif

__global__ void __launch_bounds__(NWAVES * 64, 2) fwd_kernel(Args args) {
    extern __shared__ __attribute__((aligned(16))) unsigned char lds_raw[];
    cg::grid_group grid = cg::this_grid();
    Frame F;
    F.lds = (LAS unsigned char*)lds_raw;
#define REFRESH() do { int t_ = threadIdx.x; asm volatile("" : "+v"(t_)); F.tid = t_; F.lane = t_ & 63; F.wave = __builtin_amdgcn_readfirstlane(t_ >> 6); F.gw = blockIdx.x * NWAVES + F.wave; } while (0)
    F.G = gridDim.x; F.NGW = F.G * NWAVES; REFRESH();
    F.in = args.in; F.out = args.out; F.ws = args.ws;
    const int lo = args.ph_lo, hi = args.ph_hi;
    volatile LAS unsigned* MISC = (volatile LAS unsigned*)(F.lds + LDSCTL_OFF);
    if (threadIdx.x < 16) MISC[threadIdx.x] = 0u;
    __syncthreads();
    (void)xcd_barrier_post((unsigned*)(args.ws + WS_CTL), MISC + 8);
#ifndef KMASK
#define KMASK 0x1ff
#endif
#define IN(k) (lo <= (k) && (k) < hi)
#define INK(kind, k) ((((KMASK) >> (kind)) & 1) && IN(k))
#define SEAM(k) do { if (IN(k) && IN((k) + 1)) { if ((k) == 0) grid.sync(); else { XcdBarrier bar_; bar_.bar = (unsigned*)(args.ws + WS_CTL); bar_.x = xb_xcc_id(); bar_.st = (volatile LAS unsigned*)(F.lds + LDSCTL_OFF) + 8; xcd_barrier(bar_); } } } while (0)

    if (INK(0, 0)) { p0_weights(F); __syncthreads(); REFRESH(); p0_rows(F); REFRESH(); p0_rotary(F, (float*)(args.ws + WS_ROT)); }
    SEAM(0);
#pragma unroll 1
    for (int layer = 0; layer < 2; ++layer) {
        const int pb = 1 + 6 * layer;
        if (INK(1, pb)) {
            pg8::Gemm g{F_XG(F), (const bf16*)(args.ws + (layer == 0 ? WS_WAB : WS_WC)), MPAD, 4096, 1024}; pg8::StaticOrder S; S.init(MPAD, 4096, F.G, (int)blockIdx.x);
            pg8::EpiBf16 E{F_Z(F), 4096, layer == 0 ? (const float*)nullptr : (const float*)F_SSQ(F)};
            pg8::gemm_phase<pg8::EpiBf16, pg8::StaticOrder, false>(F.lds, g, S, E);
        }
        SEAM(pb);
        if (INK(2, pb + 1)) { REFRESH(); if (layer == 0) mixer_layer0(F); else mixer_layer1(F); }
        SEAM(pb + 1);
        if (INK(3, pb + 2)) {
            pg8::Gemm g{F_XN(F), (const bf16*)(args.ws + (layer == 0 ? WS_WOAB : WS_WOC)), MPAD, 1024, 1024}; pg8::StaticOrder S; S.init(MPAD, 1024, F.G, (int)blockIdx.x);
            pg8::EpiResid E{F_X0(F), F_X1(F), PM_META, DM, F_XG(F), F.in[20] + (size_t)layer * DM, F_SSQ(F)};
            pg8::gemm_phase<pg8::EpiResid, pg8::StaticOrder, false>(F.lds, g, S, E);
        }
        SEAM(pb + 2);
        if (INK(5, pb + 3)) {
            pg8::Gemm g{F_XG(F), (const bf16*)(args.ws + WS_WF1) + (size_t)layer * NFF * 1024, MPAD, NFF, 1024}; pg8::StaticOrder S; S.init(MPAD, NFF, F.G, (int)blockIdx.x);
            EpiFfn E{F_Z(F), F.in[22] + (size_t)layer * 3 * DFF, F.in[23] + (size_t)layer * DFF, F.in[7] + (size_t)layer * 128 * 2 * DFF, F.out + O_FS + (size_t)layer * 128 * 2 * DFF, F_SBL(F), F_SBF(F), F_SSQ(F)};
            pg8::gemm_phase<EpiFfn, pg8::StaticOrder, true>(F.lds, g, S, E);
        }
        SEAM(pb + 3);
        if (INK(6, pb + 4)) { REFRESH(); ffn_fixup(F, layer); }
        SEAM(pb + 4);
        if (INK(7, pb + 5)) {
            pg8::Gemm g{F_Z(F), (const bf16*)(args.ws + WS_WF2) + (size_t)layer * 1024 * DFF, MPAD, 1024, DFF}; pg8::StaticOrder S; S.init(MPAD, 1024, F.G, (int)blockIdx.x);
            pg8::EpiResid E{F_X0(F), F_X1(F), PM_META, DM, layer == 0 ? F_XG(F) : (bf16*)nullptr, F.in[9] + DM, F_SSQ(F)};
            pg8::gemm_phase<pg8::EpiResid, pg8::StaticOrder, false>(F.lds, g, S, E);
        }
        SEAM(pb + 5);
    }
    if (INK(8, 13)) { REFRESH(); rms_final(F, F.in[25]); }
#undef IN
#undef REFRESH
#undef INK
#undef SEAM
}

extern "C" void kernel_launch(void* const* d_in, const int* in_sizes, int n_in, void* d_out, int out_size, void* d_ws, size_t ws_size, hipStream_t stream) {
    static int grid = 0;
    if (grid == 0) {
        if (n_in != 26 || (size_t)out_size != O_END || ws_size < WS_END) { fprintf(stderr, "kernel_launch: unexpected shapes: n_in %d out %d ws %zu\n", n_in, out_size, ws_size); grid = -1; return; }
        int dev = 0, cus = 0, per_cu = 0;
        if (hipGetDevice(&dev) != hipSuccess || hipDeviceGetAttribute(&cus, hipDeviceAttributeMultiprocessorCount, dev) != hipSuccess) { grid = -1; return; }
        if (hipFuncSetAttribute((const void*)fwd_kernel, hipFuncAttributeMaxDynamicSharedMemorySize, LDS_BYTES) != hipSuccess) { fprintf(stderr, "kernel_launch: hipFuncSetAttribute failed\n"); grid = -1; return; }
        if (hipOccupancyMaxActiveBlocksPerMultiprocessor(&per_cu, (const void*)fwd_kernel, NWAVES * 64, LDS_BYTES) != hipSuccess || per_cu < 1) { fprintf(stderr, "kernel_launch: occupancy query says %d\n", per_cu); per_cu = 1; }
        (void)hipGetLastError();
        grid = cus;
    }
    if (grid < 0) return;
    if (hipMemsetAsync((char*)d_ws + WS_CTL, 0, 16384, stream) != hipSuccess) { fprintf(stderr, "kernel_launch: hipMemsetAsync failed\n"); return; }
    Args a{};
    for (int i = 0; i < 26; ++i) a.in[i] = (const float*)d_in[i];
    a.out = (float*)d_out; a.ws = (unsigned char*)d_ws;
#if MK_N_LAUNCHES == 1
    a.ph_lo = 0; a.ph_hi = NPHASE;
    void* kargs[] = {&a};
    hipError_t e = hipLaunchCooperativeKernel((const void*)fwd_kernel, dim3(grid), dim3(NWAVES * 64), kargs, LDS_BYTES, stream);
    if (e != hipSuccess) fprintf(stderr, "kernel_launch: cooperative launch failed: %s (grid %d)\n", hipGetErrorString(e), grid);
#else
    for (int p = 0; p < NPHASE; ++p) {
        a.ph_lo = p; a.ph_hi = p + 1;
        hipLaunchKernelGGL(fwd_kernel, dim3(grid), dim3(NWAVES * 64), LDS_BYTES, stream, a);
    }
#endif
}
```

Baseline: 2.015 ms.

## Run sample-group decode chain on side workgroups overlapped with prompt phases

Replaces the uniform per-phase schedule with a 21-step program. The sample rows (5 M-tiles) run their whole layer chain (out-proj, FFN up, down, next in-proj) on workgroups 64+ behind a separate sub-grid barrier. Meanwhile workgroups 0-63 do the long prompt mixer scans. The meta-token prefix mixing becomes its own small side unit, and sample intermediates get separate workspace buffers so the two groups do not collide. The aim is to fill the idle time while the 64 prompt scan units run. The costs are more barriers, more complex control flow, and a hard requirement of at least 128 CUs.

```diff
diff --git a/kernel.hip b/kernel.hip
--- a/kernel.hip
+++ b/kernel.hip
@@ -3,7 +3,7 @@
 #include <cstdio>
 #include <cstdint>
 namespace cg = cooperative_groups;
-#define MK_N_LAUNCHES 1
+
 namespace pg8 {
 #define PG8_LAS __attribute__((address_space(3)))
 typedef unsigned short bf16_t;
@@ -21,13 +21,13 @@
 struct Gemm { const bf16_t* A; const bf16_t* Bt; int M, N, K; };
 
 struct StaticOrder {
-    int nM, nN, nwg, G, c;
-    __host__ __device__ void init(int M, int N, int G_, int c_) { nM = M / BM; nN = N / BM; nwg = nM * nN; G = G_; c = c_; }
+    int nM, nN, nwg, G, c, pm0;
+    __host__ __device__ void init(int nMt, int N, int G_, int c_, int pm0_) { nM = nMt; nN = N / BM; nwg = nM * nN; G = G_; c = c_; pm0 = pm0_; }
     __host__ __device__ bool next(int i, Unit& u) const {
         const long L = (long)i * G + c; if (L >= nwg) return false;
         int wgid = (int)L; { const int q = nwg / NXCD, r = nwg % NXCD, xcd = wgid % NXCD, off = wgid / NXCD; wgid = (xcd < r ? xcd * (q + 1) : r * (q + 1) + (xcd - r) * q) + off; }
         const int nig = WGM * nN, gid = wgid / nig, fm = gid * WGM, gsz = (nM - fm) < WGM ? (nM - fm) : WGM;
-        u.pm = fm + ((wgid % nig) % gsz); u.pn = (wgid % nig) / gsz; return true;
+        u.pm = pm0 + fm + ((wgid % nig) % gsz); u.pn = (wgid % nig) / gsz; return true;
     }
     __device__ __forceinline__ void a_ready(const Unit&) const {}
     __device__ __forceinline__ void done(const Unit&) const {}
@@ -42,8 +42,9 @@
 }
 struct EpiBf16 {
     static constexpr bool PERM = true, AFTER_DRAIN = false;
-    bf16_t* O; int ldc; const float* ssq;
+    bf16_t* O0; bf16_t* O1; int pm_split; int ldc; const float* ssq;
     __device__ __forceinline__ void operator()(f32x4 (&acc)[2][2][4][2], const Unit& u, int wr, int wc, int fr, int fq) const {
+        bf16_t* O = (u.pm < pm_split) ? O0 : O1;
         const int row0 = u.pm * BM + wr * 64 + fr; const int col0 = u.pn * BM + wc * 32 + 8 * fq;
         float rsv[2][4];
 #pragma unroll
@@ -217,7 +218,10 @@
 constexpr size_t WS_ROT = 240 * MiB;
 constexpr size_t WS_XG = 242 * MiB;
 constexpr size_t WS_SSQ = 277 * MiB;
-constexpr size_t WS_END = 279 * MiB;
+constexpr size_t WS_ZS = 279 * MiB;
+constexpr size_t WS_ZS2 = 290 * MiB;
+constexpr size_t WS_HS = 301 * MiB;
+constexpr size_t WS_END = 309 * MiB;
 static_assert(WS_XN + (size_t)MPAD * DM * 2 <= WS_Z && WS_Z + (size_t)MPAD * 4096 * 2 <= WS_XM && WS_SBL + (size_t)NGRP * 2 * DFF * 4 <= WS_SBF && WS_SBF + (size_t)NGRP * 4 * DFF * 4 <= WS_END, "ws map");
 
 constexpr int LDS_BYTES = 147456;
@@ -264,6 +268,9 @@
 #define F_XG(F) ((bf16*)((F).ws + WS_XG))
 #define F_SSQ(F) ((float*)((F).ws + WS_SSQ))
 #define F_Z(F) ((bf16*)((F).ws + WS_Z))
+#define F_ZS1(F, layer) ((bf16*)((F).ws + ((layer) == 0 ? WS_ZS : WS_ZS2)) - (size_t)ROW_S * 4096)
+#define F_HS1(F) ((bf16*)((F).ws + WS_HS) - (size_t)ROW_S * DFF)
+#define ZROW(F, row, layer) (((row) < ROW_S ? F_Z(F) : F_ZS1(F, layer)) + (size_t)(row) * 4096)
 #define F_GT(F) ((float*)((F).ws + WS_G))
 #define F_SBL(F) ((float*)((F).ws + WS_SBL))
 #define F_SBF(F) ((float*)((F).ws + WS_SBF))
@@ -345,8 +352,9 @@
 
 struct EpiFfn {
     static constexpr bool PERM = true, AFTER_DRAIN = false;
-    bf16* H; const float* cw; const float* cb; const float* cst; float* cso; float* sbl; float* sbf; const float* ssq;
+    bf16* H0; bf16* H1; const float* cw; const float* cb; const float* cst; float* cso; float* sbl; float* sbf; const float* ssq;
     __device__ __forceinline__ void operator()(f32x4 (&acc)[2][2][4][2], const pg8::Unit& u, int wr, int wc, int fr, int fq) const {
+        bf16* H = (u.pm < 64) ? H0 : H1;
         const int ch0 = 128 * u.pn + 32 * wc + 8 * fq;
         const int tok0 = 256 * u.pm + 128 * wr + 8 * fr;
         const int grp = 2 * u.pm + wr;
@@ -446,16 +454,17 @@
     }
 }
 
-#define MX_SC_PARAMS(scv, row0, ntok, nmc, pos0) do { if (prompt) { if ((scv) == 0) { row0 = ROW_M; ntok = 16; nmc = 1; pos0 = 0; } else { row0 = b * 2048 + ((scv) - 1) * 64; ntok = 64; nmc = 4; pos0 = 16 + ((scv) - 1) * 64; } } \
+#define MX_SC_PARAMS(scv, row0, ntok, nmc, pos0) do { if (mode != 1) { if ((scv) == 0) { row0 = ROW_M; ntok = 16; nmc = 1; pos0 = 0; } else { row0 = b * 2048 + ((scv) - 1) * 64; ntok = 64; nmc = 4; pos0 = 16 + ((scv) - 1) * 64; } } \
         else { row0 = ROW_S + 8 * b; ntok = 8; nmc = 1; pos0 = 2064; } } while (0)
 
 template <int TYPE>
-__device__ __forceinline__ void mix_sg_unit(Frame& F, int b, int h, bool prompt, const float* rot) {
+__device__ __forceinline__ void mix_sg_unit(Frame& F, int b, int h, int mode  , const float* rot) {
+    const bool prompt = (mode != 1);
     const int tid = F.tid, lane = F.lane, w = F.wave, r16 = lane & 15, q = lane >> 4;
     const int tk = tid >> 3, p = tid & 7;
     LAS unsigned char* L = F.lds;
     LAS float* OB = (LAS float*)(L + MX_OB); LAS float* RP = (LAS float*)(L + MX_RP); LAS float* DI = (LAS float*)(L + MX_DI);
-    const bf16* Z = F_Z(F); bf16* MIX = F_XN(F);
+    bf16* MIX = F_XN(F);
     const int qcol = (TYPE == 0 ? 0 : 2048) + 128 * h, kcol = (TYPE == 0 ? 512 : 2560) + 128 * h, vcol = (TYPE == 0 ? 1024 : 3072) + 128 * h, gcol = (TYPE == 0 ? 1536 : 3584) + 128 * h, mcol = (TYPE == 0 ? 0 : 512) + 128 * h;
     f32x4 S[8]; f32x4 nacc = {0.f, 0.f, 0.f, 0.f}; float m0 = 0.f;
 #pragma unroll
@@ -476,11 +485,11 @@
     const float bias_i = (TYPE == 0) ? F.in[11][h] : 0.f, bias_f = (TYPE == 0) ? F.in[12][h] : 0.f;
     LAS float* GN = (LAS float*)(L + MX_GN);
     if (tid < 128) GN[tid] = (TYPE == 0 ? F.in[13] : F.in[14])[128 * h + tid];
-    const int nsc = prompt ? 33 : 1;
+    const int nsc = (mode == 0) ? 33 : 1;
     u32x4 pa[6]; f32x4 pr[4]; float pli = 0.f, plf = 0.f; u32x4 pg[2];
     const u32x4 z4 = {0u, 0u, 0u, 0u};
 #define SG_LOAD(scv) do { int row0_, ntok_, nmc_, pos0_; MX_SC_PARAMS(scv, row0_, ntok_, nmc_, pos0_); (void)nmc_; \
-        const bool valid_ = tk < ntok_; const bf16* zr_ = Z + (size_t)(row0_ + (valid_ ? tk : 0)) * 4096; \
+        const bool valid_ = tk < ntok_; const bf16* zr_ = ZROW(F, row0_ + (valid_ ? tk : 0), 0); \
         _Pragma("unroll") for (int i_ = 0; i_ < 6; ++i_) pa[i_] = z4; \
         if (valid_) { pa[4] = *(const u32x4*)(zr_ + vcol + 16 * p); pa[5] = *(const u32x4*)(zr_ + vcol + 16 * p + 8); \
             if (TYPE == 0) { pa[0] = *(const u32x4*)(zr_ + qcol + 16 * p); pa[1] = *(const u32x4*)(zr_ + qcol + 16 * p + 8); pa[2] = *(const u32x4*)(zr_ + kcol + 16 * p); pa[3] = *(const u32x4*)(zr_ + kcol + 16 * p + 8); } \
@@ -534,7 +543,7 @@
         }
         __syncthreads();
         if (sc + 1 < nsc) SG_LOAD(sc + 1);
-        { const bool valid = tk < ntok; const bf16* zr = Z + (size_t)(row0 + (valid ? tk : 0)) * 4096 + gcol + 16 * p; pg[0] = *(const u32x4*)zr; pg[1] = *(const u32x4*)(zr + 8); }
+        { const bool valid = tk < ntok; const bf16* zr = ZROW(F, row0 + (valid ? tk : 0), 0) + gcol + 16 * p; pg[0] = *(const u32x4*)zr; pg[1] = *(const u32x4*)(zr + 8); }
 #pragma unroll 1
         for (int mc = 0; mc < nmc; ++mc) {
             {
@@ -620,7 +629,7 @@
             for (int c = 0; c < 4; ++c) { o[c] = o[c] - mu; vs += (o[c].x * o[c].x + o[c].y * o[c].y) + (o[c].z * o[c].z + o[c].w * o[c].w); }
             vs += __shfl_xor(vs, 1); vs += __shfl_xor(vs, 2); vs += __shfl_xor(vs, 4);
             const float rstd = rsqrtf(vs * (1.f / 128.f) + EPS);
-            if (valid) {
+            if (valid && !(mode == 0 && sc == 0)) {
                 unsigned ow[8];
 #pragma unroll
                 for (int c = 0; c < 4; ++c) {
@@ -638,7 +647,7 @@
     }
 #undef SG_LOAD
     __syncthreads();
-    {
+    if (mode != 2) {
         float* So = F.out + (TYPE == 0 ? (prompt ? O_CP : O_CS) : (prompt ? O_RP : O_RS)) + (size_t)(b * 4 + h) * 16384;
 #pragma unroll
         for (int mt = 0; mt < 8; ++mt)
@@ -653,13 +662,14 @@
     }
 }
 
-__device__ __forceinline__ void mix_hg_unit(Frame& F, int b, int h, bool prompt) {
+__device__ __forceinline__ void mix_hg_unit(Frame& F, int b, int h, int mode) {
+    const bool prompt = (mode != 1);
     const int tid = F.tid, lane = F.lane, w = F.wave, r16 = lane & 15, q = lane >> 4;
     const int tk = tid >> 3, p = tid & 7;
     const int amc = w >> 1, app = q + 4 * (w & 1);
     LAS unsigned char* L = F.lds;
     LAS float* GD = (LAS float*)(L + MX_GD); LAS float* OB = (LAS float*)(L + MX_OB);
-    const bf16* Z = F_Z(F); bf16* MIX = F_XN(F);
+    bf16* MIX = F_XN(F);
     f32x4 S[8];
 #pragma unroll
     for (int mt = 0; mt < 8; ++mt) S[mt] = (f32x4){0.f, 0.f, 0.f, 0.f};
@@ -673,11 +683,11 @@
     LAS float* GN = (LAS float*)(L + MX_GN); LAS float* LB = (LAS float*)(L + MX_LB);
     if (tid < 128) { GN[tid] = F.in[18][128 * h + tid]; LB[tid] = sigmoidf_(F.in[16][1024 + 128 * h + tid] - F.in[16][128 * h + tid]); }
     __syncthreads();
-    const int nsc = prompt ? 33 : 1;
+    const int nsc = (mode == 0) ? 33 : 1;
     u32x4 pa[6]; u32x4 pg[2];
     const u32x4 z4 = {0u, 0u, 0u, 0u};
 #define HG_LOAD(scv) do { int row0_, ntok_, nmc_, pos0_; MX_SC_PARAMS(scv, row0_, ntok_, nmc_, pos0_); (void)pos0_; \
-        const int t_ = 16 * amc + r16; const bool valid_ = (amc < nmc_) && (t_ < ntok_); const bf16* zr_ = Z + (size_t)(row0_ + (valid_ ? t_ : 0)) * 4096 + 128 * h + 16 * app; \
+        const int t_ = 16 * amc + r16; const bool valid_ = (amc < nmc_) && (t_ < ntok_); const bf16* zr_ = ZROW(F, row0_ + (valid_ ? t_ : 0), 1) + 128 * h + 16 * app; \
         _Pragma("unroll") for (int i_ = 0; i_ < 6; ++i_) pa[i_] = z4; \
         if (valid_) { pa[0] = *(const u32x4*)zr_; pa[1] = *(const u32x4*)(zr_ + 8); pa[2] = *(const u32x4*)(zr_ + 1024); pa[3] = *(const u32x4*)(zr_ + 1032); pa[4] = *(const u32x4*)(zr_ + 2048); pa[5] = *(const u32x4*)(zr_ + 2056); } } while (0)
     HG_LOAD(0);
@@ -718,7 +728,7 @@
         }
         __syncthreads();
         if (sc + 1 < nsc) HG_LOAD(sc + 1);
-        { const bool valid = tk < ntok; const bf16* zr = Z + (size_t)(row0 + (valid ? tk : 0)) * 4096 + 3072 + 128 * h + 16 * p; pg[0] = *(const u32x4*)zr; pg[1] = *(const u32x4*)(zr + 8); }
+        { const bool valid = tk < ntok; const bf16* zr = ZROW(F, row0 + (valid ? tk : 0), 1) + 3072 + 128 * h + 16 * p; pg[0] = *(const u32x4*)zr; pg[1] = *(const u32x4*)(zr + 8); }
 #pragma unroll 1
         for (int mc = 0; mc < nmc; ++mc) {
             {
@@ -778,7 +788,7 @@
             for (int c = 0; c < 4; ++c) vs += (o[c].x * o[c].x + o[c].y * o[c].y) + (o[c].z * o[c].z + o[c].w * o[c].w);
             vs += __shfl_xor(vs, 1); vs += __shfl_xor(vs, 2); vs += __shfl_xor(vs, 4);
             const float rstd = rsqrtf(vs * (1.f / 128.f) + EPS);
-            if (valid) {
+            if (valid && !(mode == 0 && sc == 0)) {
                 unsigned ow[8];
 #pragma unroll
                 for (int c = 0; c < 4; ++c) {
@@ -796,7 +806,7 @@
     }
 #undef HG_LOAD
     __syncthreads();
-    {
+    if (mode != 2) {
         float* So = F.out + (prompt ? O_HP : O_HS) + (size_t)(b * 8 + h) * 16384;
 #pragma unroll
         for (int mt = 0; mt < 8; ++mt)
@@ -806,28 +816,23 @@
 }
 
 __device__ __forceinline__ void mixer_layer0(Frame& F) {
-    constexpr int NU = 64 + 1024;
     const float* rot = (const float*)(F.ws + WS_ROT);
-    int u0, ustep, uend;
-    if (F.G > 128) { if (blockIdx.x < 64) { u0 = blockIdx.x; ustep = NU; uend = 64; } else { u0 = 64 + (blockIdx.x - 64); ustep = F.G - 64; uend = NU; } } else { u0 = blockIdx.x; ustep = F.G; uend = NU; }
+    if (blockIdx.x < 64) { const int u = blockIdx.x, ty = u >> 5, bh = u & 31; if (ty == 0) mix_sg_unit<0>(F, bh >> 2, bh & 3, 0, rot); else mix_sg_unit<1>(F, bh >> 2, bh & 3, 0, rot); return; }
 #pragma unroll 1
-    for (int u = u0; u < uend; u += ustep) {
-        int ty, bh; const bool prompt = u < 64;
-        if (prompt) { ty = u >> 5; bh = u & 31; } else { const int su = u - 64; ty = su >> 9; bh = su & 511; }
-        if (ty == 0) mix_sg_unit<0>(F, bh >> 2, bh & 3, prompt, rot); else mix_sg_unit<1>(F, bh >> 2, bh & 3, prompt, rot);
+    for (int u = blockIdx.x - 64; u < 1024 + 8; u += F.G - 64) {
+        int ty, bh, mode;
+        if (u < 1024) { ty = u >> 9; bh = u & 511; mode = 1; } else { ty = (u - 1024) >> 2; bh = (u - 1024) & 3; mode = 2; }
+        if (ty == 0) mix_sg_unit<0>(F, bh >> 2, bh & 3, mode, rot); else mix_sg_unit<1>(F, bh >> 2, bh & 3, mode, rot);
     }
 }
 __device__ __forceinline__ void mixer_layer1(Frame& F) {
-    constexpr int NU = 64 + 1024;
-    int u0, ustep, uend;
-    if (F.G > 128) { if (blockIdx.x < 64) { u0 = blockIdx.x; ustep = NU; uend = 64; } else { u0 = 64 + (blockIdx.x - 64); ustep = F.G - 64; uend = NU; } } else { u0 = blockIdx.x; ustep = F.G; uend = NU; }
+    if (blockIdx.x < 64) { mix_hg_unit(F, blockIdx.x >> 3, blockIdx.x & 7, 0); return; }
 #pragma unroll 1
-    for (int u = u0; u < uend; u += ustep) {
-        const bool prompt = u < 64; const int bh = prompt ? u : u - 64;
-        mix_hg_unit(F, bh >> 3, bh & 7, prompt);
-    }
-}
-constexpr int NPHASE = 14;
+    for (int u = blockIdx.x - 64; u < 1024 + 8; u += F.G - 64) {
+        if (u < 1024) mix_hg_unit(F, u >> 3, u & 7, 1); else mix_hg_unit(F, 0, u - 1024, 2);
+    }
+}
+constexpr int NSTEP = 21;
 constexpr int LDSCTL_OFF = 139264;
 #define RLX_AGENT __ATOMIC_RELAXED, __HIP_MEMORY_SCOPE_AGENT
 #define XB_TMO      128
@@ -846,17 +851,17 @@
     if ((++_sp & 255u) == 0u) { if (xb_ld(&(bar)[XB_TMO])) break; if (_sp > XB_SPIN_CAP) { atomicAdd(&(bar)[XB_TMO], 1u); break; } } } } while (0)
 
 struct XcdBarrier {
+    unsigned gsz;
     unsigned* bar; unsigned x;
     volatile LAS unsigned* st;
 };
 
-__device__ __forceinline__ XcdBarrier xcd_barrier_post(unsigned* bar, volatile LAS unsigned* st) {
-    XcdBarrier b; b.bar = bar; b.x = xb_xcc_id(); b.st = st;
+__device__ __forceinline__ XcdBarrier xcd_barrier_post(unsigned* bar, volatile LAS unsigned* st, unsigned gsz) {
+    XcdBarrier b; b.gsz = gsz; b.bar = bar; b.x = xb_xcc_id(); b.st = st;
     if (threadIdx.x == 0) (void)xb_add(&bar[XB_XCNT(b.x)], 1u);
     return b;
 }
-__device__ __forceinline__ void xcd_barrier_complete(unsigned* bar, unsigned x, unsigned& nloc, unsigned& nx) {
-    const unsigned G = gridDim.x * gridDim.y * gridDim.z;
+__device__ __forceinline__ void xcd_barrier_complete(unsigned* bar, unsigned x, unsigned G, unsigned& nloc, unsigned& nx) {
     unsigned sum, cnt, mine, sp = 0u;
     for (;;) {
         sum = 0u; cnt = 0u; mine = 0u;
@@ -876,7 +881,7 @@
         unsigned* bar = b.bar;
         __builtin_amdgcn_s_waitcnt(0);
         unsigned nloc = b.st[0], nx = b.st[1];
-        if (nloc == 0u) { xcd_barrier_complete(bar, b.x, nloc, nx); b.st[0] = nloc; b.st[1] = nx; }
+        if (nloc == 0u) { xcd_barrier_complete(bar, b.x, b.gsz, nloc, nx); b.st[0] = nloc; b.st[1] = nx; }
         const unsigned old = xb_add(&bar[XB_XSUB(b.x)], 1u);
         const unsigned gen = old / nloc;
         if (old + 1u == (gen + 1u) * nloc) {
@@ -898,9 +903,34 @@
     __syncthreads();
 }
 
-#ifndef MK_N_LAUNCHES
-#define MK_N_LAUNCHES 1
-#endif
+
+enum { K_P0 = 0, K_IN = 1, K_MIX = 2, K_OUT = 3, K_UP = 5, K_FIX = 6, K_DOWN = 7, K_FINAL = 8 };
+struct Step { int kind, layer, side, tile0, nt, pre; };
+__device__ __forceinline__ Step get_step(int pc) {
+    switch (pc) {
+        case 0:  return Step{K_P0, 0, 0, 0, 0, 0};
+        case 1:  return Step{K_IN, 0, 0, 0, 69, 1};
+        case 2:  return Step{K_MIX, 0, 0, 0, 0, 1};
+        case 3:  return Step{K_OUT, 0, 1, 64, 5, 2};
+        case 4:  return Step{K_UP, 0, 1, 64, 5, 2};
+        case 5:  return Step{K_DOWN, 0, 1, 64, 5, 2};
+        case 6:  return Step{K_IN, 1, 1, 64, 5, 2};
+        case 7:  return Step{K_OUT, 0, 0, 0, 64, 1};
+        case 8:  return Step{K_UP, 0, 0, 0, 64, 1};
+        case 9:  return Step{K_FIX, 0, 0, 0, 0, 1};
+        case 10: return Step{K_DOWN, 0, 0, 0, 64, 1};
+        case 11: return Step{K_IN, 1, 0, 0, 64, 1};
+        case 12: return Step{K_MIX, 1, 0, 0, 0, 1};
+        case 13: return Step{K_OUT, 1, 1, 64, 5, 2};
+        case 14: return Step{K_UP, 1, 1, 64, 5, 2};
+        case 15: return Step{K_DOWN, 1, 1, 64, 5, 2};
+        case 16: return Step{K_OUT, 1, 0, 0, 64, 1};
+        case 17: return Step{K_UP, 1, 0, 0, 64, 1};
+        case 18: return Step{K_FIX, 1, 0, 0, 0, 1};
+        case 19: return Step{K_DOWN, 1, 0, 0, 64, 1};
+        default: return Step{K_FINAL, 0, 0, 0, 0, 1};
+    }
+}
 
 __global__ void __launch_bounds__(NWAVES * 64, 2) fwd_kernel(Args args) {
     extern __shared__ __attribute__((aligned(16))) unsigned char lds_raw[];
@@ -910,57 +940,47 @@
 #define REFRESH() do { int t_ = threadIdx.x; asm volatile("" : "+v"(t_)); F.tid = t_; F.lane = t_ & 63; F.wave = __builtin_amdgcn_readfirstlane(t_ >> 6); F.gw = blockIdx.x * NWAVES + F.wave; } while (0)
     F.G = gridDim.x; F.NGW = F.G * NWAVES; REFRESH();
     F.in = args.in; F.out = args.out; F.ws = args.ws;
-    const int lo = args.ph_lo, hi = args.ph_hi;
     volatile LAS unsigned* MISC = (volatile LAS unsigned*)(F.lds + LDSCTL_OFF);
     if (threadIdx.x < 16) MISC[threadIdx.x] = 0u;
     __syncthreads();
-    (void)xcd_barrier_post((unsigned*)(args.ws + WS_CTL), MISC + 8);
+    const bool side_wg = blockIdx.x >= 64;
+    (void)xcd_barrier_post((unsigned*)(args.ws + WS_CTL), MISC + 8, F.G);
+    if (side_wg) (void)xcd_barrier_post((unsigned*)(args.ws + WS_CTL) + 4096, MISC + 10, F.G - 64);
 #ifndef KMASK
 #define KMASK 0x1ff
 #endif
-#define IN(k) (lo <= (k) && (k) < hi)
-#define INK(kind, k) ((((KMASK) >> (kind)) & 1) && IN(k))
-#define SEAM(k) do { if (IN(k) && IN((k) + 1)) { if ((k) == 0) grid.sync(); else { XcdBarrier bar_; bar_.bar = (unsigned*)(args.ws + WS_CTL); bar_.x = xb_xcc_id(); bar_.st = (volatile LAS unsigned*)(F.lds + LDSCTL_OFF) + 8; xcd_barrier(bar_); } } } while (0)
-
-    if (INK(0, 0)) { p0_weights(F); __syncthreads(); REFRESH(); p0_rows(F); REFRESH(); p0_rotary(F, (float*)(args.ws + WS_ROT)); }
-    SEAM(0);
+#define INK(kind) ((((KMASK) >> (kind)) & 1) != 0)
 #pragma unroll 1
-    for (int layer = 0; layer < 2; ++layer) {
-        const int pb = 1 + 6 * layer;
-        if (INK(1, pb)) {
-            pg8::Gemm g{F_XG(F), (const bf16*)(args.ws + (layer == 0 ? WS_WAB : WS_WC)), MPAD, 4096, 1024}; pg8::StaticOrder S; S.init(MPAD, 4096, F.G, (int)blockIdx.x);
-            pg8::EpiBf16 E{F_Z(F), 4096, layer == 0 ? (const float*)nullptr : (const float*)F_SSQ(F)};
-            pg8::gemm_phase<pg8::EpiBf16, pg8::StaticOrder, false>(F.lds, g, S, E);
-        }
-        SEAM(pb);
-        if (INK(2, pb + 1)) { REFRESH(); if (layer == 0) mixer_layer0(F); else mixer_layer1(F); }
-        SEAM(pb + 1);
-        if (INK(3, pb + 2)) {
-            pg8::Gemm g{F_XN(F), (const bf16*)(args.ws + (layer == 0 ? WS_WOAB : WS_WOC)), MPAD, 1024, 1024}; pg8::StaticOrder S; S.init(MPAD, 1024, F.G, (int)blockIdx.x);
+    for (int pc = 0; pc < NSTEP; ++pc) {
+        const Step st = get_step(pc);
+        if (st.pre == 1) { if (pc == 1) grid.sync(); else { XcdBarrier bar_; bar_.gsz = F.G; bar_.bar = (unsigned*)(args.ws + WS_CTL); bar_.x = xb_xcc_id(); bar_.st = (volatile LAS unsigned*)(F.lds + LDSCTL_OFF) + 8; xcd_barrier(bar_); } }
+        if (st.side && !side_wg) continue;
+        if (st.pre == 2) { XcdBarrier bar_; bar_.gsz = F.G - 64; bar_.bar = (unsigned*)(args.ws + WS_CTL) + 4096; bar_.x = xb_xcc_id(); bar_.st = (volatile LAS unsigned*)(F.lds + LDSCTL_OFF) + 10; xcd_barrier(bar_); }
+        const int layer = st.layer;
+        const int Gs = st.side ? F.G - 64 : F.G, cs = st.side ? (int)blockIdx.x - 64 : (int)blockIdx.x;
+        if (st.kind == K_P0) { if (INK(0)) { REFRESH(); p0_weights(F); __syncthreads(); REFRESH(); p0_rows(F); REFRESH(); p0_rotary(F, (float*)(args.ws + WS_ROT)); } }
+        else if (st.kind == K_IN) { if (INK(1)) {
+            pg8::Gemm g{F_XG(F), (const bf16*)(args.ws + (layer == 0 ? WS_WAB : WS_WC)), MPAD, 4096, 1024}; pg8::StaticOrder S; S.init(st.nt, 4096, Gs, cs, st.tile0);
+            pg8::EpiBf16 E{F_Z(F), F_ZS1(F, layer), 64, 4096, layer == 0 ? (const float*)nullptr : (const float*)F_SSQ(F)};
+            pg8::gemm_phase<pg8::EpiBf16, pg8::StaticOrder, false>(F.lds, g, S, E); } }
+        else if (st.kind == K_MIX) { if (INK(2)) { REFRESH(); if (layer == 0) mixer_layer0(F); else mixer_layer1(F); } }
+        else if (st.kind == K_OUT) { if (INK(3)) {
+            pg8::Gemm g{F_XN(F), (const bf16*)(args.ws + (layer == 0 ? WS_WOAB : WS_WOC)), MPAD, 1024, 1024}; pg8::StaticOrder S; S.init(st.nt, 1024, Gs, cs, st.tile0);
             pg8::EpiResid E{F_X0(F), F_X1(F), PM_META, DM, F_XG(F), F.in[20] + (size_t)layer * DM, F_SSQ(F)};
-            pg8::gemm_phase<pg8::EpiResid, pg8::StaticOrder, false>(F.lds, g, S, E);
-        }
-        SEAM(pb + 2);
-        if (INK(5, pb + 3)) {
-            pg8::Gemm g{F_XG(F), (const bf16*)(args.ws + WS_WF1) + (size_t)layer * NFF * 1024, MPAD, NFF, 1024}; pg8::StaticOrder S; S.init(MPAD, NFF, F.G, (int)blockIdx.x);
-            EpiFfn E{F_Z(F), F.in[22] + (size_t)layer * 3 * DFF, F.in[23] + (size_t)layer * DFF, F.in[7] + (size_t)layer * 128 * 2 * DFF, F.out + O_FS + (size_t)layer * 128 * 2 * DFF, F_SBL(F), F_SBF(F), F_SSQ(F)};
-            pg8::gemm_phase<EpiFfn, pg8::StaticOrder, true>(F.lds, g, S, E);
-        }
-        SEAM(pb + 3);
-        if (INK(6, pb + 4)) { REFRESH(); ffn_fixup(F, layer); }
-        SEAM(pb + 4);
-        if (INK(7, pb + 5)) {
-            pg8::Gemm g{F_Z(F), (const bf16*)(args.ws + WS_WF2) + (size_t)layer * 1024 * DFF, MPAD, 1024, DFF}; pg8::StaticOrder S; S.init(MPAD, 1024, F.G, (int)blockIdx.x);
+            pg8::gemm_phase<pg8::EpiResid, pg8::StaticOrder, false>(F.lds, g, S, E); } }
+        else if (st.kind == K_UP) { if (INK(5)) {
+            pg8::Gemm g{F_XG(F), (const bf16*)(args.ws + WS_WF1) + (size_t)layer * NFF * 1024, MPAD, NFF, 1024}; pg8::StaticOrder S; S.init(st.nt, NFF, Gs, cs, st.tile0);
+            EpiFfn E{F_Z(F), F_HS1(F), F.in[22] + (size_t)layer * 3 * DFF, F.in[23] + (size_t)layer * DFF, F.in[7] + (size_t)layer * 128 * 2 * DFF, F.out + O_FS + (size_t)layer * 128 * 2 * DFF, F_SBL(F), F_SBF(F), F_SSQ(F)};
+            pg8::gemm_phase<EpiFfn, pg8::StaticOrder, true>(F.lds, g, S, E); } }
+        else if (st.kind == K_FIX) { if (INK(6)) { REFRESH(); ffn_fixup(F, layer); } }
+        else if (st.kind == K_DOWN) { if (INK(7)) {
+            pg8::Gemm g{st.side ? F_HS1(F) : F_Z(F), (const bf16*)(args.ws + WS_WF2) + (size_t)layer * 1024 * DFF, MPAD, 1024, DFF}; pg8::StaticOrder S; S.init(st.nt, 1024, Gs, cs, st.tile0);
             pg8::EpiResid E{F_X0(F), F_X1(F), PM_META, DM, layer == 0 ? F_XG(F) : (bf16*)nullptr, F.in[9] + DM, F_SSQ(F)};
-            pg8::gemm_phase<pg8::EpiResid, pg8::StaticOrder, false>(F.lds, g, S, E);
-        }
-        SEAM(pb + 5);
-    }
-    if (INK(8, 13)) { REFRESH(); rms_final(F, F.in[25]); }
-#undef IN
+            pg8::gemm_phase<pg8::EpiResid, pg8::StaticOrder, false>(F.lds, g, S, E); } }
+        else { if (INK(8)) { REFRESH(); rms_final(F, F.in[25]); } }
+    }
+#undef INK
 #undef REFRESH
-#undef INK
-#undef SEAM
 }
 
 extern "C" void kernel_launch(void* const* d_in, const int* in_sizes, int n_in, void* d_out, int out_size, void* d_ws, size_t ws_size, hipStream_t stream) {
@@ -973,21 +993,15 @@
         if (hipOccupancyMaxActiveBlocksPerMultiprocessor(&per_cu, (const void*)fwd_kernel, NWAVES * 64, LDS_BYTES) != hipSuccess || per_cu < 1) { fprintf(stderr, "kernel_launch: occupancy query says %d\n", per_cu); per_cu = 1; }
         (void)hipGetLastError();
         grid = cus;
+        if (grid < 128) { fprintf(stderr, "kernel_launch: this kernel's static work split needs >= 128 CUs (got %d)\n", grid); grid = -1; return; }
     }
     if (grid < 0) return;
-    if (hipMemsetAsync((char*)d_ws + WS_CTL, 0, 16384, stream) != hipSuccess) { fprintf(stderr, "kernel_launch: hipMemsetAsync failed\n"); return; }
+    if (hipMemsetAsync((char*)d_ws + WS_CTL, 0, 32768, stream) != hipSuccess) { fprintf(stderr, "kernel_launch: hipMemsetAsync failed\n"); return; }
     Args a{};
     for (int i = 0; i < 26; ++i) a.in[i] = (const float*)d_in[i];
     a.out = (float*)d_out; a.ws = (unsigned char*)d_ws;
-#if MK_N_LAUNCHES == 1
-    a.ph_lo = 0; a.ph_hi = NPHASE;
+    a.ph_lo = 0; a.ph_hi = NSTEP;
     void* kargs[] = {&a};
     hipError_t e = hipLaunchCooperativeKernel((const void*)fwd_kernel, dim3(grid), dim3(NWAVES * 64), kargs, LDS_BYTES, stream);
     if (e != hipSuccess) fprintf(stderr, "kernel_launch: cooperative launch failed: %s (grid %d)\n", hipGetErrorString(e), grid);
-#else
-    for (int p = 0; p < NPHASE; ++p) {
-        a.ph_lo = p; a.ph_hi = p + 1;
-        hipLaunchKernelGGL(fwd_kernel, dim3(grid), dim3(NWAVES * 64), LDS_BYTES, stream, a);
-    }
-#endif
-}
+}
```

Result: faster. 1.827 ms (-9.3%).
